# Performance work log

Hardware: AMD Instinct MI355X
Metric: run time of the kernel (lower is better)

## Reference

```python
"""Hybrid streaming-encoder residual block (1 layer).

Parallel token mixers on one RMS-normalised input, merged by per-channel sigmoid gates:
  A: chunked gMLP spatial gating. u * (W_s v + b) over blocks of 128 positions, with a
     chunk-causal (64-frame chunk) lower-block-triangular W_s per channel group.
  B: Griffin recurrent branch. Width-4 causal depthwise conv, then RG-LRU, times a GELU gate.
Then a dense SwiGLU channel mixer and a Gemma-3n style gated per-layer input embedding.
Every sub-layer uses sandwich RMSNorm.

Inputs:  x (BATCH, SEQ, D_MODEL), p (DEPTH, BATCH, SEQ, 256), per-layer weights stacked on DEPTH.
Output:  (BATCH, SEQ, D_MODEL)
"""
import jax, jax.numpy as jnp
from jax import lax

D_MODEL = 1024
BATCH = 8
SEQ = 8192
DEPTH = 1

CHUNK = 64
GMLP_BLOCK = 128
GMLP_WIDTH = D_MODEL
GMLP_GROUPS = 8
GMLP_GROUP_DIM = GMLP_WIDTH // GMLP_GROUPS
LRU_WIDTH = D_MODEL
LRU_HEADS = 16
LRU_HEAD_DIM = LRU_WIDTH // LRU_HEADS
CONV_WIDTH = 4
LRU_C = 8.0
D_FF = ((-(-8 * D_MODEL // 3) + 255) // 256) * 256
PLE_DIM = 256
EPS = 1e-6
SPLITS = (GMLP_WIDTH, 2 * GMLP_WIDTH, 2 * GMLP_WIDTH + LRU_WIDTH,
          2 * GMLP_WIDTH + 2 * LRU_WIDTH, 2 * GMLP_WIDTH + 2 * LRU_WIDTH + D_MODEL)
IN_COLS = 2 * GMLP_WIDTH + 2 * LRU_WIDTH + 2 * D_MODEL


def rms_norm(x, g):
    xf = x.astype(jnp.float32)
    y = xf * lax.rsqrt(jnp.mean(xf * xf, axis=-1, keepdims=True) + EPS)
    return (y * g.astype(jnp.float32)).astype(x.dtype)


def layer_norm(x, g, b):
    xf = x.astype(jnp.float32)
    mu = jnp.mean(xf, axis=-1, keepdims=True)
    var = jnp.mean(jnp.square(xf - mu), axis=-1, keepdims=True)
    y = (xf - mu) * lax.rsqrt(var + EPS)
    return (y * g.astype(jnp.float32) + b.astype(jnp.float32)).astype(x.dtype)


def gmlp_spatial_gate(u, v, ln_g, ln_b, w_s, b_s):
    bsz, seq, _ = v.shape
    n_blk = seq // GMLP_BLOCK
    v = layer_norm(v, ln_g, ln_b)
    vb = v.reshape(bsz, n_blk, GMLP_BLOCK, GMLP_GROUPS, GMLP_GROUP_DIM)
    chunk_id = jnp.arange(GMLP_BLOCK) // CHUNK
    mask = chunk_id[None, :] <= chunk_id[:, None]
    w = jnp.where(mask[None], w_s, jnp.zeros_like(w_s))
    mixed = jnp.einsum('gij,bnjgc->bnigc', w, vb) + b_s.T[None, None, :, :, None]
    return u * mixed.reshape(bsz, seq, GMLP_WIDTH)


def causal_depthwise_conv(x, w, b):
    c = x.shape[-1]
    y = lax.conv_general_dilated(
        x, w[:, None, :].astype(x.dtype), window_strides=(1,),
        padding=[(CONV_WIDTH - 1, 0)],
        dimension_numbers=('NWC', 'WIO', 'NWC'), feature_group_count=c)
    return y + b


def block_diag_linear(x, w, b):
    bsz, seq, _ = x.shape
    xh = x.reshape(bsz, seq, LRU_HEADS, LRU_HEAD_DIM)
    y = jnp.einsum('bshi,hij->bshj', xh, w).reshape(bsz, seq, LRU_WIDTH)
    return y + b


def rg_lru(x, w_r, b_r, w_i, b_i, lam):
    r = jax.nn.sigmoid(block_diag_linear(x, w_r, b_r).astype(jnp.float32))
    i = jax.nn.sigmoid(block_diag_linear(x, w_i, b_i).astype(jnp.float32))
    log_a = -LRU_C * r * jax.nn.softplus(-lam.astype(jnp.float32))
    a = jnp.exp(log_a)
    gated_x = jnp.sqrt(-jnp.expm1(2.0 * log_a)) * (i * x.astype(jnp.float32))

    def combine(left, right):
        a1, h1 = left
        a2, h2 = right
        return a1 * a2, a2 * h1 + h2

    _, h = lax.associative_scan(combine, (a, gated_x), axis=1)
    return h.astype(x.dtype)


def setup_inputs(seed: int = 0) -> dict:
    key = jax.random.key(seed)
    ks = iter(jax.random.split(key, 40))

    def nrm(shape, fan_in):
        return jax.random.normal(next(ks), shape, jnp.float32) * (fan_in ** -0.5)

    def gain(shape):
        return 1.0 + 0.05 * jax.random.normal(next(ks), shape, jnp.float32)

    def bias(shape, scale=0.02):
        return scale * jax.random.normal(next(ks), shape, jnp.float32)

    L = DEPTH
    x = jax.random.normal(next(ks), (BATCH, SEQ, D_MODEL), jnp.float32)
    p = jax.random.normal(next(ks), (L, BATCH, SEQ, PLE_DIM), jnp.float32)
    a0 = jax.random.uniform(next(ks), (L, LRU_WIDTH), jnp.float32, minval=0.9, maxval=0.999)
    s = a0 ** (1.0 / LRU_C)
    lru_lambda = jnp.log(s) - jnp.log1p(-s)
    return {
        "x": x,
        "p": p,
        "norm_mix_pre": gain((L, D_MODEL)),
        "norm_mix_post": gain((L, D_MODEL)),
        "w_in": nrm((L, D_MODEL, IN_COLS), D_MODEL),
        "gmlp_ln_g": gain((L, GMLP_WIDTH)),
        "gmlp_ln_b": bias((L, GMLP_WIDTH)),
        "gmlp_w_s": nrm((L, GMLP_GROUPS, GMLP_BLOCK, GMLP_BLOCK), GMLP_BLOCK),
        "gmlp_b_s": 1.0 + 0.1 * jax.random.normal(next(ks), (L, GMLP_GROUPS, GMLP_BLOCK), jnp.float32),
        "conv_w": nrm((L, CONV_WIDTH, LRU_WIDTH), CONV_WIDTH),
        "conv_b": bias((L, LRU_WIDTH)),
        "lru_w_r": nrm((L, LRU_HEADS, LRU_HEAD_DIM, LRU_HEAD_DIM), LRU_HEAD_DIM),
        "lru_b_r": bias((L, LRU_WIDTH)),
        "lru_w_i": nrm((L, LRU_HEADS, LRU_HEAD_DIM, LRU_HEAD_DIM), LRU_HEAD_DIM),
        "lru_b_i": bias((L, LRU_WIDTH)),
        "lru_lambda": lru_lambda,
        "w_branch_a": nrm((L, GMLP_WIDTH, D_MODEL), GMLP_WIDTH),
        "w_branch_b": nrm((L, LRU_WIDTH, D_MODEL), LRU_WIDTH),
        "w_out": nrm((L, D_MODEL, D_MODEL), D_MODEL),
        "norm_ffn_pre": gain((L, D_MODEL)),
        "norm_ffn_post": gain((L, D_MODEL)),
        "ffn_w_gate": nrm((L, D_MODEL, D_FF), D_MODEL),
        "ffn_w_up": nrm((L, D_MODEL, D_FF), D_MODEL),
        "ffn_w_down": nrm((L, D_FF, D_MODEL), D_FF),
        "norm_ple_pre": gain((L, D_MODEL)),
        "norm_ple_post": gain((L, D_MODEL)),
        "ple_w_in": nrm((L, PLE_DIM, D_MODEL), PLE_DIM),
        "ple_w_gate": nrm((L, D_MODEL, D_MODEL), D_MODEL),
    }


def reference(x, p, norm_mix_pre, norm_mix_post, w_in, gmlp_ln_g, gmlp_ln_b, gmlp_w_s,
              gmlp_b_s, conv_w, conv_b, lru_w_r, lru_b_r, lru_w_i, lru_b_i, lru_lambda,
              w_branch_a, w_branch_b, w_out, norm_ffn_pre, norm_ffn_post, ffn_w_gate,
              ffn_w_up, ffn_w_down, norm_ple_pre, norm_ple_post, ple_w_in, ple_w_gate):
    for l in range(DEPTH):
        h = rms_norm(x, norm_mix_pre[l])
        z = h @ w_in[l]
        u, v, xr, yr, ga, gb = jnp.split(z, SPLITS, axis=-1)
        a_out = gmlp_spatial_gate(jax.nn.gelu(u), jax.nn.gelu(v), gmlp_ln_g[l], gmlp_ln_b[l],
                                  gmlp_w_s[l], gmlp_b_s[l])
        xr = causal_depthwise_conv(xr, conv_w[l], conv_b[l])
        b_out = rg_lru(xr, lru_w_r[l], lru_b_r[l], lru_w_i[l], lru_b_i[l], lru_lambda[l]) * jax.nn.gelu(yr)
        merged = jax.nn.sigmoid(ga) * (a_out @ w_branch_a[l]) + jax.nn.sigmoid(gb) * (b_out @ w_branch_b[l])
        x = x + rms_norm(merged @ w_out[l], norm_mix_post[l])
        h = rms_norm(x, norm_ffn_pre[l])
        f = (jax.nn.silu(h @ ffn_w_gate[l]) * (h @ ffn_w_up[l])) @ ffn_w_down[l]
        x = x + rms_norm(f, norm_ffn_post[l])
        gate = jax.nn.sigmoid(rms_norm(x, norm_ple_pre[l]) @ ple_w_gate[l])
        e = p[l] @ ple_w_in[l]
        x = x + rms_norm(gate * e, norm_ple_post[l])
    return x
```

## Files before the change

### kernel.hip

```cpp
#include <hip/hip_runtime.h>
#include <hip/hip_cooperative_groups.h>
#include <cstdio>
#include <cstdint>
namespace cg = cooperative_groups;
#ifndef REP_MASK
#define REP_MASK 0
#endif
#ifndef MK_ONE
#define MK_ONE 1
#endif
namespace pg8 {
#define PG8_LAS __attribute__((address_space(3)))
typedef unsigned short bf16_t;
typedef short bf16x8 __attribute__((ext_vector_type(8)));
typedef float f32x4 __attribute__((ext_vector_type(4)));
typedef unsigned u32x4 __attribute__((ext_vector_type(4)));
constexpr int BM = 256, BK = 64, HALF = 128, HTB = HALF * BK * 2  , STAGE_BYTES = 8 * HTB, NXCD = 8, WGM = 8;

__host__ __device__ __forceinline__ int lds_byte(int r, int c) { const int st = (r >> 4) * 2 + (c >> 5), rr = r & 15, cc = c & 31, ob = rr * 64 + cc * 2; return st * 1024 + (ob ^ (((ob >> 9) & 1) << 5)); }
__host__ __device__ __forceinline__ void stage_rc(int b, int& R, int& C) { const int st = b / 1024, sb = b % 1024, swz = sb ^ (((sb >> 9) & 1) << 5); R = (st >> 1) * 16 + swz / 64; C = (st & 1) * 32 + (swz % 64) / 2; }
__host__ __device__ __forceinline__ int perm32(int rho) { const int n = rho >> 4, i = rho & 15; return 8 * (i >> 2) + 4 * n + (i & 3); }

struct Unit { int pm, pn; };
struct Gemm { const bf16_t* A; const bf16_t* Bt; int M, N, K, lda; };

struct StaticOrder {
    int nM, nN, nwg, G, c;
    __host__ __device__ void init(int M, int N, int G_, int c_) { nM = M / BM; nN = N / BM; nwg = nM * nN; G = G_; c = c_; }
    __host__ __device__ bool next(int i, Unit& u) const {
        const long L = (long)i * G + c; if (L >= nwg) return false;
        int wgid = (int)L; { const int q = nwg / NXCD, r = nwg % NXCD, xcd = wgid % NXCD, off = wgid / NXCD; wgid = (xcd < r ? xcd * (q + 1) : r * (q + 1) + (xcd - r) * q) + off; }
        const int nig = WGM * nN, gid = wgid / nig, fm = gid * WGM, gsz = (nM - fm) < WGM ? (nM - fm) : WGM;
        u.pm = fm + ((wgid % nig) % gsz); u.pn = (wgid % nig) / gsz; return true;
    }
    __device__ __forceinline__ void a_ready(const Unit&) const {}
    __device__ __forceinline__ void done(const Unit&) const {}
};

__device__ __forceinline__ unsigned cvt_pk_bf16(float lo, float hi) { unsigned r; asm volatile("v_cvt_pk_bf16_f32 %0, %1, %2" : "=v"(r) : "v"(lo), "v"(hi)); return r; }
typedef float f32x2 __attribute__((ext_vector_type(2)));
template <class Epi, class Sched, bool ALIGN_EPI = false, bool SP2 = false>
__device__ __forceinline__ void gemm_phase(PG8_LAS unsigned char* lds, const Gemm g, const Sched& S, const Epi& E) {
    const int tid = threadIdx.x, wid = __builtin_amdgcn_readfirstlane(tid >> 6), lane = tid & 63, wr = wid >> 2, wc = wid & 3, fr = lane & 15, fq = lane >> 4;
    const int K = g.K, nt = K / BK;
    unsigned voffA[2], voffB[2];
#pragma unroll
    for (int i = 0; i < 2; ++i) { int R, C; stage_rc(tid * 16 + i * 8192, R, C); const int Rb = Epi::PERM ? ((R & ~31) + perm32(R & 31)) : R;
        voffA[i] = (unsigned)(R * g.lda + C) * 2u; voffB[i] = (unsigned)(Rb * K + C) * 2u; }
    const size_t kstep = (size_t)(BK * 2);
    const size_t hstepA = (size_t)HALF * g.lda * 2, hstepB = (size_t)HALF * K * 2;
    const size_t tstepA = 2 * hstepA, tstepB = 2 * hstepB;
    const unsigned ldsw = (unsigned)wid * 1024u;
    const int aoff = lds_byte(wr * 64 + fr, fq * 8), boff = lds_byte(wc * 32 + fr, fq * 8);
#define PG8_SA(b, h) (((b) * 2 + (h)) * HTB)
#define PG8_SB(b, h) ((4 + (b) * 2 + (h)) * HTB)
#define PG8_STAGE(bufoff, gbase, voff) do { _Pragma("unroll") for (int _i = 0; _i < 2; ++_i) \
        __builtin_amdgcn_global_load_lds((const unsigned*)((const char*)(gbase) + (voff)[_i]), (PG8_LAS unsigned*)(lds + (bufoff) + ldsw + _i * 8192), 16, 0, 0); } while (0)
#define PG8_LDA(dst, b, h) do { _Pragma("unroll") for (int m = 0; m < 4; ++m) _Pragma("unroll") for (int k = 0; k < 2; ++k) dst[m][k] = *(const PG8_LAS bf16x8*)(lds + PG8_SA(b, h) + aoff + m * 2048 + k * 1024); } while (0)
#define PG8_LDB(dst, b, h) do { _Pragma("unroll") for (int n = 0; n < 2; ++n) _Pragma("unroll") for (int k = 0; k < 2; ++k) dst[n][k] = *(const PG8_LAS bf16x8*)(lds + PG8_SB(b, h) + boff + n * 2048 + k * 1024); } while (0)
#define PG8_MMA(ai, bj, At, Bt) do { __builtin_amdgcn_s_setprio(1); _Pragma("unroll") for (int m = 0; m < 4; ++m) _Pragma("unroll") for (int n = 0; n < 2; ++n) _Pragma("unroll") for (int k = 0; k < 2; ++k) \
        acc[ai][bj][m][n] = __builtin_amdgcn_mfma_f32_16x16x32_bf16(Bt[n][k], At[m][k], acc[ai][bj][m][n], 0, 0, 0); __builtin_amdgcn_s_setprio(0); } while (0)
#define PG8_WAIT_V(n) asm volatile("s_waitcnt vmcnt(" #n ")" ::: "memory")
#define PG8_WAIT_L(n) asm volatile("s_waitcnt lgkmcnt(" #n ")" ::: "memory")
#define PG8_BAR __builtin_amdgcn_s_barrier()
#define PG8_SCHED __builtin_amdgcn_sched_barrier(0)
    Unit cur, nxt; int ui = 0;
    if (!S.next(0, cur)) return;
    f32x4 acc[2][2][4][2];
#pragma unroll
    for (int a = 0; a < 2; ++a)
#pragma unroll
        for (int b = 0; b < 2; ++b)
#pragma unroll
            for (int m = 0; m < 4; ++m)
#pragma unroll
                for (int n = 0; n < 2; ++n) acc[a][b][m][n] = (f32x4){0.f, 0.f, 0.f, 0.f};
    bf16x8 At[4][2], B0[2][2], B1[2][2];
    const char* cA = (const char*)g.A + (size_t)cur.pm * tstepA; const char* cB = (const char*)g.Bt + (size_t)cur.pn * tstepB;
    S.a_ready(cur);
    if constexpr (SP2) {
        PG8_STAGE(PG8_SB(0, 0), cB, voffB); PG8_STAGE(PG8_SB(0, 1), cB + hstepB, voffB); PG8_STAGE(PG8_SA(0, 0), cA, voffA); PG8_STAGE(PG8_SA(0, 1), cA + hstepA, voffA);
        if (wr == 1) PG8_BAR;
        PG8_WAIT_V(2); PG8_BAR;
        PG8_STAGE(PG8_SB(1, 0), cB + kstep, voffB); PG8_STAGE(PG8_SA(1, 0), cA + kstep, voffA); PG8_STAGE(PG8_SB(1, 1), cB + hstepB + kstep, voffB);
        PG8_WAIT_V(6); PG8_BAR;
    } else {
        PG8_STAGE(PG8_SB(0, 0), cB, voffB); PG8_STAGE(PG8_SA(0, 0), cA, voffA); PG8_STAGE(PG8_SB(0, 1), cB + hstepB, voffB); PG8_STAGE(PG8_SA(0, 1), cA + hstepA, voffA);
        if (wr == 1) PG8_BAR;
        PG8_WAIT_V(4); PG8_BAR;
        PG8_STAGE(PG8_SB(1, 0), cB + kstep, voffB); PG8_STAGE(PG8_SA(1, 0), cA + kstep, voffA); PG8_STAGE(PG8_SB(1, 1), cB + hstepB + kstep, voffB);
        PG8_WAIT_V(6); PG8_BAR;
    }
    for (;;) {
        const bool has_next = S.next(ui + 1, nxt);
        const char* nA = has_next ? (const char*)g.A + (size_t)nxt.pm * tstepA : cA; const char* nB = has_next ? (const char*)g.Bt + (size_t)nxt.pn * tstepB : cB;
        for (int t = 0; t < nt; t += 2) {
            const bool last = (t == nt - 2);
            const char* a1 = cA + (size_t)(t + 1) * kstep;
            const char* a2 = last ? nA : cA + (size_t)(t + 2) * kstep; const char* b2 = last ? nB : cB + (size_t)(t + 2) * kstep;
            const char* a3 = a2 + kstep; const char* b3 = b2 + kstep;
            if (last && has_next) S.a_ready(nxt);
            if constexpr (SP2) {
            PG8_LDB(B0, 0, 0); PG8_LDB(B1, 0, 1); PG8_SCHED; PG8_LDA(At, 0, 0); PG8_STAGE(PG8_SA(1, 1), a1 + hstepA, voffA);
            PG8_WAIT_V(8); PG8_WAIT_L(0); PG8_BAR; PG8_MMA(0, 0, At, B0); PG8_MMA(0, 1, At, B1); PG8_BAR; PG8_SCHED;
            PG8_LDA(At, 0, 1); PG8_STAGE(PG8_SB(0, 0), b2, voffB); PG8_STAGE(PG8_SB(0, 1), b2 + hstepB, voffB); PG8_STAGE(PG8_SA(0, 0), a2, voffA);
            PG8_WAIT_V(8); PG8_WAIT_L(0); PG8_BAR; PG8_MMA(1, 0, At, B0); PG8_MMA(1, 1, At, B1); PG8_BAR; PG8_SCHED;
            PG8_LDB(B0, 1, 0); PG8_LDB(B1, 1, 1); PG8_SCHED; PG8_LDA(At, 1, 0); PG8_STAGE(PG8_SA(0, 1), a2 + hstepA, voffA);
            PG8_WAIT_V(8); PG8_WAIT_L(0); PG8_BAR; PG8_MMA(0, 0, At, B0); PG8_MMA(0, 1, At, B1); PG8_BAR; PG8_SCHED;
            PG8_LDA(At, 1, 1); PG8_STAGE(PG8_SB(1, 0), b3, voffB); PG8_STAGE(PG8_SB(1, 1), b3 + hstepB, voffB); PG8_STAGE(PG8_SA(1, 0), a3, voffA);
            PG8_WAIT_V(8); PG8_WAIT_L(0); PG8_BAR; PG8_MMA(1, 0, At, B0); PG8_MMA(1, 1, At, B1); PG8_BAR; PG8_SCHED;
            } else {
            PG8_LDB(B0, 0, 0); PG8_SCHED; PG8_LDA(At, 0, 0); PG8_STAGE(PG8_SA(1, 1), a1 + hstepA, voffA);
            PG8_WAIT_L(8); PG8_BAR; PG8_WAIT_L(0); PG8_MMA(0, 0, At, B0); PG8_BAR; PG8_SCHED;
            PG8_LDB(B1, 0, 1); PG8_STAGE(PG8_SB(0, 0), b2, voffB);
            PG8_BAR; PG8_WAIT_L(0); PG8_MMA(0, 1, At, B1); PG8_BAR;
            PG8_LDA(At, 0, 1); PG8_STAGE(PG8_SA(0, 0), a2, voffA);
            PG8_BAR; PG8_WAIT_L(0); PG8_MMA(1, 0, At, B0); PG8_BAR; PG8_SCHED;
            PG8_STAGE(PG8_SB(0, 1), b2 + hstepB, voffB);
            PG8_WAIT_V(6); PG8_BAR; PG8_MMA(1, 1, At, B1); PG8_BAR;
            PG8_LDB(B0, 1, 0); PG8_SCHED; PG8_LDA(At, 1, 0); PG8_STAGE(PG8_SA(0, 1), a2 + hstepA, voffA);
            PG8_WAIT_L(8); PG8_BAR; PG8_WAIT_L(0); PG8_MMA(0, 0, At, B0); PG8_BAR; PG8_SCHED;
            PG8_LDB(B1, 1, 1); PG8_STAGE(PG8_SB(1, 0), b3, voffB);
            PG8_BAR; PG8_WAIT_L(0); PG8_MMA(0, 1, At, B1); PG8_BAR;
            PG8_LDA(At, 1, 1); PG8_STAGE(PG8_SA(1, 0), a3, voffA);
            PG8_BAR; PG8_WAIT_L(0); PG8_MMA(1, 0, At, B0); PG8_BAR; PG8_SCHED;
            PG8_STAGE(PG8_SB(1, 1), b3 + hstepB, voffB);
            PG8_WAIT_V(6); PG8_BAR; PG8_MMA(1, 1, At, B1); PG8_BAR;
            }
        }
        if constexpr (ALIGN_EPI) { if (wr == 0) PG8_BAR; }
        if constexpr (!Epi::AFTER_DRAIN) { E(acc, cur, wr, wc, fr, fq); S.done(cur); }
        if (!has_next) break;
#pragma unroll
        for (int a = 0; a < 2; ++a)
#pragma unroll
            for (int b = 0; b < 2; ++b)
#pragma unroll
                for (int m = 0; m < 4; ++m)
#pragma unroll
                    for (int n = 0; n < 2; ++n) acc[a][b][m][n] = (f32x4){0.f, 0.f, 0.f, 0.f};
        cur = nxt; cA = nA; cB = nB; ++ui;
        if constexpr (ALIGN_EPI) { if (wr == 1) PG8_BAR; }
    }
    PG8_WAIT_V(0);
    if constexpr (!ALIGN_EPI) { if (wr == 0) PG8_BAR; }
    PG8_BAR;
    if constexpr (Epi::AFTER_DRAIN) { E.fused(acc, cur, wr, wc, fr, fq, lds, wid, lane); S.done(cur); }
#undef PG8_SA
#undef PG8_SB
#undef PG8_STAGE
#undef PG8_LDA
#undef PG8_LDB
#undef PG8_MMA
#undef PG8_WAIT_V
#undef PG8_WAIT_L
#undef PG8_BAR
#undef PG8_SCHED
}
}
using pg8::bf16_t; using pg8::bf16x8; using pg8::f32x4; using pg8::u32x4; using pg8::Unit; using pg8::cvt_pk_bf16;
#define LAS __attribute__((address_space(3)))
typedef unsigned u32x2 __attribute__((ext_vector_type(2)));

constexpr int DM = 1024, BATCH = 8, SEQ = 8192, M = BATCH * SEQ, NIN = 6144, DFF = 2816, NGU = 2 * DFF, PLE = 256, ZLD = 6144;
constexpr float EPS = 1e-6f;
constexpr size_t MiB = 1u << 20;
constexpr size_t WS_WIN = 1 * MiB, WS_WA = 13 * MiB, WS_WB = 15 * MiB, WS_WO = 17 * MiB, WS_WPG = 19 * MiB, WS_WGU = 21 * MiB, WS_WDN = 32 * MiB, WS_WPIN = 38 * MiB;
constexpr size_t WS_WSB = 38 * MiB + 512 * 1024, WS_BIASP = 38 * MiB + 768 * 1024, WS_LRT = 39 * MiB;
constexpr size_t WS_PB = 40 * MiB, WS_H = 72 * MiB, WS_Z = 200 * MiB, WS_ACT = 200 * MiB, WS_F = 552 * MiB, WS_GE = 680 * MiB, WS_END = 968 * MiB;
constexpr int NWAVES = 8, NTHR = 512, LDS_BYTES = 147456;

__device__ __forceinline__ float bf_lo(unsigned w) { return __builtin_bit_cast(float, w << 16); }
__device__ __forceinline__ float bf_hi(unsigned w) { return __builtin_bit_cast(float, w & 0xffff0000u); }
__device__ __forceinline__ float bf1(unsigned short h) { return __builtin_bit_cast(float, ((unsigned)h) << 16); }
__device__ __forceinline__ unsigned short f2bf(float f) { unsigned u = __builtin_bit_cast(unsigned, f); return (unsigned short)((u + 0x7fffu + ((u >> 16) & 1u)) >> 16); }
__device__ __forceinline__ float fsigmoid(float x) { return __builtin_amdgcn_rcpf(1.0f + __builtin_amdgcn_exp2f(-1.4426950408889634f * x)); }
__device__ __forceinline__ float fgelu(float x) { const float u = x * (0.7978845608028654f + 0.035677408136300125f * x * x); return x * __builtin_amdgcn_rcpf(1.0f + __builtin_amdgcn_exp2f(-2.8853900817779268f * u)); }
__device__ __forceinline__ float wave_sum(float v) {
#pragma unroll
    for (int o = 1; o < 64; o <<= 1) v += __shfl_xor(v, o);
    return v;
}

#define EPI_LOOP_BEGIN \
    const int row0 = u.pm * 256 + wr * 64 + fr, col0 = u.pn * 256 + wc * 32 + 8 * fq; \
    _Pragma("unroll") for (int ai = 0; ai < 2; ++ai) _Pragma("unroll") for (int m = 0; m < 4; ++m) { const size_t row = (size_t)(row0 + ai * 128 + m * 16); \
    _Pragma("unroll") for (int bj = 0; bj < 2; ++bj) { const int col = col0 + bj * 128; f32x4 v0 = acc[ai][bj][m][0], v1 = acc[ai][bj][m][1];
#define EPI_LOOP_END } }
__device__ __forceinline__ u32x4 pack8(f32x4 v0, f32x4 v1) { u32x4 w; w.x = cvt_pk_bf16(v0[0], v0[1]); w.y = cvt_pk_bf16(v0[2], v0[3]); w.z = cvt_pk_bf16(v1[0], v1[1]); w.w = cvt_pk_bf16(v1[2], v1[3]); return w; }

struct EpiZ {
    static constexpr bool PERM = true, AFTER_DRAIN = false; bf16_t* Z;
    __device__ __forceinline__ void operator()(const f32x4 (&acc)[2][2][4][2], const Unit& u, int wr, int wc, int fr, int fq) const {
        const int sec = u.pn >> 2; const int mode = (sec == 2) ? 0 : (sec >= 4 ? 2 : 1);
        EPI_LOOP_BEGIN
            if (mode == 1) {
#pragma unroll
                for (int e = 0; e < 4; ++e) { v0[e] = fgelu(v0[e]); v1[e] = fgelu(v1[e]); }
            } else if (mode == 2) {
#pragma unroll
                for (int e = 0; e < 4; ++e) { v0[e] = fsigmoid(v0[e]); v1[e] = fsigmoid(v1[e]); }
            }
            *(u32x4*)(Z + row * ZLD + col) = pack8(v0, v1);
        EPI_LOOP_END
    }
};
struct EpiPlain {
    static constexpr bool PERM = true, AFTER_DRAIN = false; bf16_t* O; int ldc;
    __device__ __forceinline__ void operator()(const f32x4 (&acc)[2][2][4][2], const Unit& u, int wr, int wc, int fr, int fq) const {
        EPI_LOOP_BEGIN
            *(u32x4*)(O + row * ldc + col) = pack8(v0, v1);
        EPI_LOOP_END
    }
};
__device__ __forceinline__ void mul8(f32x4& v0, f32x4& v1, const u32x4 w) { v0[0] *= bf_lo(w.x); v0[1] *= bf_hi(w.x); v0[2] *= bf_lo(w.y); v0[3] *= bf_hi(w.y); v1[0] *= bf_lo(w.z); v1[1] *= bf_hi(w.z); v1[2] *= bf_lo(w.w); v1[3] *= bf_hi(w.w); }
__device__ __forceinline__ void add8(f32x4& v0, f32x4& v1, const u32x4 w) { v0[0] += bf_lo(w.x); v0[1] += bf_hi(w.x); v0[2] += bf_lo(w.y); v0[3] += bf_hi(w.y); v1[0] += bf_lo(w.z); v1[1] += bf_hi(w.z); v1[2] += bf_lo(w.w); v1[3] += bf_hi(w.w); }
template <bool ADD> struct EpiGate {
    static constexpr bool PERM = true, AFTER_DRAIN = false; bf16_t* O; const bf16_t* G; int ld;
    __device__ __forceinline__ void operator()(const f32x4 (&acc)[2][2][4][2], const Unit& u, int wr, int wc, int fr, int fq) const {
        const int row0 = u.pm * 256 + wr * 64 + fr, col0 = u.pn * 256 + wc * 32 + 8 * fq;
#pragma unroll
        for (int ai = 0; ai < 2; ++ai) {
            u32x4 gw[4][2], ow[4][2];
#pragma unroll
            for (int m = 0; m < 4; ++m)
#pragma unroll
                for (int bj = 0; bj < 2; ++bj) { const size_t off = (size_t)(row0 + ai * 128 + m * 16) * ld + col0 + bj * 128; gw[m][bj] = *(const u32x4*)(G + off); if (ADD) ow[m][bj] = *(const u32x4*)(O + off); }
#pragma unroll
            for (int m = 0; m < 4; ++m)
#pragma unroll
                for (int bj = 0; bj < 2; ++bj) { const size_t off = (size_t)(row0 + ai * 128 + m * 16) * ld + col0 + bj * 128; f32x4 v0 = acc[ai][bj][m][0], v1 = acc[ai][bj][m][1];
                    mul8(v0, v1, gw[m][bj]); if (ADD) add8(v0, v1, ow[m][bj]);
                    *(u32x4*)(O + off) = pack8(v0, v1); }
        }
    }
};
struct EpiSwiglu {
    static constexpr bool PERM = true, AFTER_DRAIN = false; bf16_t* O;
    __device__ __forceinline__ void operator()(const f32x4 (&acc)[2][2][4][2], const Unit& u, int wr, int wc, int fr, int fq) const {
        EPI_LOOP_BEGIN
            const int hid = u.pn * 128 + bj * 64 + wc * 16 + 4 * fq; (void)col;
            f32x4 o;
#pragma unroll
            for (int e = 0; e < 4; ++e) o[e] = v0[e] * fsigmoid(v0[e]) * v1[e];
            u32x2 w; w.x = cvt_pk_bf16(o[0], o[1]); w.y = cvt_pk_bf16(o[2], o[3]);
            *(u32x2*)(O + row * DFF + hid) = w;
        EPI_LOOP_END
    }
};
struct EpiSigMul {
    static constexpr bool PERM = true, AFTER_DRAIN = false; bf16_t* O;
    __device__ __forceinline__ void operator()(const f32x4 (&acc)[2][2][4][2], const Unit& u, int wr, int wc, int fr, int fq) const {
        const int row0 = u.pm * 256 + wr * 64 + fr, col0 = u.pn * 256 + wc * 32 + 8 * fq;
#pragma unroll
        for (int ai = 0; ai < 2; ++ai) {
            u32x4 ow[4][2];
#pragma unroll
            for (int m = 0; m < 4; ++m)
#pragma unroll
                for (int bj = 0; bj < 2; ++bj) ow[m][bj] = *(const u32x4*)(O + (size_t)(row0 + ai * 128 + m * 16) * DM + col0 + bj * 128);
#pragma unroll
            for (int m = 0; m < 4; ++m)
#pragma unroll
                for (int bj = 0; bj < 2; ++bj) { f32x4 v0 = acc[ai][bj][m][0], v1 = acc[ai][bj][m][1];
#pragma unroll
                    for (int e = 0; e < 4; ++e) { v0[e] = fsigmoid(v0[e]); v1[e] = fsigmoid(v1[e]); }
                    mul8(v0, v1, ow[m][bj]);
                    *(u32x4*)(O + (size_t)(row0 + ai * 128 + m * 16) * DM + col0 + bj * 128) = pack8(v0, v1); }
        }
    }
};

struct PanelOrder {
    int nN, pm;
    __device__ void init(int N, int pm_) { nN = N / 256; pm = pm_; }
    __device__ bool next(int i, Unit& u) const { if (i >= nN) return false; u.pm = pm; u.pn = i; return true; }
    __device__ __forceinline__ void a_ready(const Unit&) const {}
    __device__ __forceinline__ void done(const Unit&) const {}
};
template <int MODE> __device__ __forceinline__ void transpose_item(const float* W, int K, int N, bf16_t* WT, LAS float* scr, int item, int lane) {
    const int nblk = N / 32, kb = item / nblk, nb = item % nblk, k0 = 64 * kb, n0 = 32 * nb;
#pragma unroll 8
    for (int i = 0; i < 32; ++i) { const int kk = 2 * i + (lane >> 5); scr[kk * 33 + (lane & 31)] = W[(size_t)(k0 + kk) * N + n0 + (lane & 31)]; }
    asm volatile("s_waitcnt lgkmcnt(0)" ::: "memory");
    const int c = lane & 7;
#pragma unroll
    for (int j = 0; j < 4; ++j) { const int n = (lane >> 3) + 8 * j; const LAS float* s = scr + (8 * c) * 33 + n;
        u32x4 o; o.x = cvt_pk_bf16(s[0 * 33], s[1 * 33]); o.y = cvt_pk_bf16(s[2 * 33], s[3 * 33]); o.z = cvt_pk_bf16(s[4 * 33], s[5 * 33]); o.w = cvt_pk_bf16(s[6 * 33], s[7 * 33]);
        const int ng = n0 + n; const int drow = (MODE == 0) ? ng : (256 * (ng >> 7) + 8 * ((ng & 127) >> 2) + (ng & 3) + 4 * (MODE - 1));
        *(u32x4*)(WT + (size_t)drow * K + k0 + 8 * c) = o; }
    asm volatile("s_waitcnt lgkmcnt(0)" ::: "memory");
}

struct Args { const float* in[28]; float* out; unsigned char* ws; int ph_lo, ph_hi; };

__device__ __forceinline__ void prologue(const __attribute__((address_space(4))) Args* ap, LAS unsigned char* lds, int gw, int NGW, int wave, int lane) {
    Args a;
    for (int i = 0; i < 28; ++i) a.in[i] = ap->in[i];
    a.out = ap->out; a.ws = ap->ws;
    unsigned char* ws = a.ws;
    LAS float* scr = (LAS float*)(lds + wave * 16384);
    constexpr int I_IN = 16 * (NIN / 32), I_SQ = 16 * 32, I_GU = 16 * (DFF / 32), I_DN = (DFF / 64) * 32, I_PI = 4 * 32;
    constexpr int NITEMS = I_IN + 4 * I_SQ + 2 * I_GU + I_DN + I_PI;
    for (int it = gw; it < NITEMS; it += NGW) {
        int r = it;
        if (r < I_IN) { transpose_item<0>(a.in[4], DM, NIN, (bf16_t*)(ws + WS_WIN), scr, r, lane); continue; } r -= I_IN;
        if (r < I_SQ) { transpose_item<0>(a.in[16], DM, DM, (bf16_t*)(ws + WS_WA), scr, r, lane); continue; } r -= I_SQ;
        if (r < I_SQ) { transpose_item<0>(a.in[17], DM, DM, (bf16_t*)(ws + WS_WB), scr, r, lane); continue; } r -= I_SQ;
        if (r < I_SQ) { transpose_item<0>(a.in[18], DM, DM, (bf16_t*)(ws + WS_WO), scr, r, lane); continue; } r -= I_SQ;
        if (r < I_SQ) { transpose_item<0>(a.in[27], DM, DM, (bf16_t*)(ws + WS_WPG), scr, r, lane); continue; } r -= I_SQ;
        if (r < I_GU) { transpose_item<1>(a.in[21], DM, DFF, (bf16_t*)(ws + WS_WGU), scr, r, lane); continue; } r -= I_GU;
        if (r < I_GU) { transpose_item<2>(a.in[22], DM, DFF, (bf16_t*)(ws + WS_WGU), scr, r, lane); continue; } r -= I_GU;
        if (r < I_DN) { transpose_item<0>(a.in[23], DFF, DM, (bf16_t*)(ws + WS_WDN), scr, r, lane); continue; } r -= I_DN;
        transpose_item<0>(a.in[26], PLE, DM, (bf16_t*)(ws + WS_WPIN), scr, r, lane);
    }
    const int gt = gw * 64 + lane, NGT = NGW * 64;
    { const float* wsrc = a.in[7]; bf16_t* d = (bf16_t*)(ws + WS_WSB);
      for (int e = gt; e < 8 * 128 * 128; e += NGT) { const int i = (e >> 7) & 127, j = e & 127; d[e] = ((j >> 6) <= (i >> 6)) ? f2bf(wsrc[e]) : (bf16_t)0; } }
    { bf16_t* d = (bf16_t*)(ws + WS_LRT); const float* cw = a.in[9];
      for (int e = gt; e < 2 * 16 * 4 * 64 * 64; e += NGT) { const int c = e & 63, j = (e >> 6) & 63, k = (e >> 12) & 3, hd = (e >> 14) & 15, which = e >> 18;
          const float* src = which ? a.in[13] : a.in[11]; d[e] = f2bf(cw[k * DM + hd * 64 + c] * src[hd * 4096 + c * 64 + j]); } }
    { float* d = (float*)(ws + WS_BIASP); const float* cb = a.in[10];
      for (int e = gt; e < 2 * DM; e += NGT) { const int which = e >> 10, ch = e & 1023, hd = ch >> 6, j = ch & 63; const float* w = (which ? a.in[13] : a.in[11]) + hd * 4096 + j;
          float acc = (which ? a.in[14] : a.in[12])[ch];
          for (int c = 0; c < 64; ++c) acc += cb[hd * 64 + c] * w[c * 64];
          d[e] = acc; }
      for (int e = gt; e < DM; e += NGT) d[2 * DM + e] = 8.0f * 1.4426950408889634f * log1pf(expf(-a.in[15][e])); }
    { const f32x4* src = (const f32x4*)a.in[1]; u32x2* d = (u32x2*)(ws + WS_PB);
      for (int e = gt; e < M * PLE / 4; e += NGT) { const f32x4 v = src[e]; u32x2 w; w.x = cvt_pk_bf16(v[0], v[1]); w.y = cvt_pk_bf16(v[2], v[3]); d[e] = w; } }
    { const float* x = a.in[0]; const float* g = a.in[2]; bf16_t* H = (bf16_t*)(ws + WS_H);
      f32x4 nx[4];
#pragma unroll
      for (int j = 0; j < 4; ++j) nx[j] = *(const f32x4*)(x + (size_t)gw * DM + 256 * j + 4 * lane);
      for (int m = gw; m < M; m += NGW) {
          f32x4 v[4]; float ss = 0.f;
#pragma unroll
          for (int j = 0; j < 4; ++j) { v[j] = nx[j]; ss += (v[j][0] * v[j][0] + v[j][1] * v[j][1]) + (v[j][2] * v[j][2] + v[j][3] * v[j][3]); }
          if (m + NGW < M) {
#pragma unroll
              for (int j = 0; j < 4; ++j) nx[j] = *(const f32x4*)(x + (size_t)(m + NGW) * DM + 256 * j + 4 * lane); }
          const float rs = rsqrtf(wave_sum(ss) * (1.f / DM) + EPS);
#pragma unroll
          for (int j = 0; j < 4; ++j) { const f32x4 gg = *(const f32x4*)(g + 256 * j + 4 * lane); u32x2 w; w.x = cvt_pk_bf16(v[j][0] * rs * gg[0], v[j][1] * rs * gg[1]); w.y = cvt_pk_bf16(v[j][2] * rs * gg[2], v[j][3] * rs * gg[3]);
              *(u32x2*)(H + (size_t)m * DM + 256 * j + 4 * lane) = w; }
      } }
}

template <bool XIN_BF16, bool XOUT_BF16>
__device__ __forceinline__ void norm_pass(const unsigned char* xin, size_t xin_pitch, const bf16_t* y, int ldy, const float* g1, unsigned char* xo, size_t xo_pitch, const float* g2, bf16_t* hn, int wave, int lane) {
    u32x4 yq[2], xb[2]; f32x4 xf[2][2];
#define NP_LOAD(r_) do { _Pragma("unroll") for (int j = 0; j < 2; ++j) { const int c0 = 512 * j + 8 * lane; yq[j] = *(const u32x4*)(y + (size_t)(r_) * ldy + c0); \
        if (XIN_BF16) xb[j] = *(const u32x4*)(xin + (size_t)(r_) * xin_pitch + 2 * c0); \
        else { xf[j][0] = *(const f32x4*)(xin + (size_t)(r_) * xin_pitch + 4 * c0); xf[j][1] = *(const f32x4*)(xin + (size_t)(r_) * xin_pitch + 4 * c0 + 16); } } } while (0)
    NP_LOAD(wave);
    for (int r = wave; r < 256; r += NWAVES) {
        float yv[16], xv[16]; float ss = 0.f;
#pragma unroll
        for (int j = 0; j < 2; ++j) { const u32x4 w = yq[j];
            yv[8 * j + 0] = bf_lo(w.x); yv[8 * j + 1] = bf_hi(w.x); yv[8 * j + 2] = bf_lo(w.y); yv[8 * j + 3] = bf_hi(w.y); yv[8 * j + 4] = bf_lo(w.z); yv[8 * j + 5] = bf_hi(w.z); yv[8 * j + 6] = bf_lo(w.w); yv[8 * j + 7] = bf_hi(w.w);
            if (XIN_BF16) { const u32x4 a = xb[j];
                xv[8 * j + 0] = bf_lo(a.x); xv[8 * j + 1] = bf_hi(a.x); xv[8 * j + 2] = bf_lo(a.y); xv[8 * j + 3] = bf_hi(a.y); xv[8 * j + 4] = bf_lo(a.z); xv[8 * j + 5] = bf_hi(a.z); xv[8 * j + 6] = bf_lo(a.w); xv[8 * j + 7] = bf_hi(a.w);
            } else {
#pragma unroll
                for (int e = 0; e < 4; ++e) { xv[8 * j + e] = xf[j][0][e]; xv[8 * j + 4 + e] = xf[j][1][e]; } } }
        if (r + NWAVES < 256) NP_LOAD(r + NWAVES);
#pragma unroll
        for (int e = 0; e < 16; ++e) ss += yv[e] * yv[e];
        const float rs = rsqrtf(wave_sum(ss) * (1.f / DM) + EPS);
        float s2 = 0.f;
#pragma unroll
        for (int j = 0; j < 2; ++j) { const int c0 = 512 * j + 8 * lane; const f32x4 ga = *(const f32x4*)(g1 + c0), gb = *(const f32x4*)(g1 + c0 + 4);
#pragma unroll
            for (int e = 0; e < 4; ++e) { xv[8 * j + e] += yv[8 * j + e] * rs * ga[e]; xv[8 * j + 4 + e] += yv[8 * j + 4 + e] * rs * gb[e]; }
            if (XOUT_BF16) { *(u32x4*)(xo + (size_t)r * xo_pitch + 2 * c0) = pack8((f32x4){xv[8 * j], xv[8 * j + 1], xv[8 * j + 2], xv[8 * j + 3]}, (f32x4){xv[8 * j + 4], xv[8 * j + 5], xv[8 * j + 6], xv[8 * j + 7]});
#pragma unroll
                for (int e = 0; e < 8; ++e) xv[8 * j + e] = bf1(f2bf(xv[8 * j + e]));
            } else { *(f32x4*)(xo + (size_t)r * xo_pitch + 4 * c0) = (f32x4){xv[8 * j], xv[8 * j + 1], xv[8 * j + 2], xv[8 * j + 3]};
                *(f32x4*)(xo + (size_t)r * xo_pitch + 4 * c0 + 16) = (f32x4){xv[8 * j + 4], xv[8 * j + 5], xv[8 * j + 6], xv[8 * j + 7]}; } }
        if (hn) {
#pragma unroll
            for (int e = 0; e < 16; ++e) s2 += xv[e] * xv[e];
            const float r2 = rsqrtf(wave_sum(s2) * (1.f / DM) + EPS);
#pragma unroll
            for (int j = 0; j < 2; ++j) { const int c0 = 512 * j + 8 * lane; const f32x4 ga = *(const f32x4*)(g2 + c0), gb = *(const f32x4*)(g2 + c0 + 4);
                f32x4 o0, o1;
#pragma unroll
                for (int e = 0; e < 4; ++e) { o0[e] = xv[8 * j + e] * r2 * ga[e]; o1[e] = xv[8 * j + 4 + e] * r2 * gb[e]; }
                *(u32x4*)(hn + (size_t)r * DM + c0) = pack8(o0, o1); }
        }
    }
#undef NP_LOAD
}
#define LDS_BARRIER() do { asm volatile("s_waitcnt lgkmcnt(0)" ::: "memory"); __builtin_amdgcn_s_barrier(); asm volatile("" ::: "memory"); } while (0)
typedef short s16x4 __attribute__((ext_vector_type(4)));
__device__ __forceinline__ void mixerA_unit(LAS unsigned char* lds, int blk, const bf16_t* Z, bf16_t* AO, const bf16_t* WSB, const float* ln_g, const float* ln_b, const float* b_s) {
    const int tid = threadIdx.x, wave = __builtin_amdgcn_readfirstlane(tid >> 6), lane = tid & 63, fr = lane & 15, fq = lane >> 4;
    LAS float* st = (LAS float*)lds;
    LAS bf16_t* Wl = (LAS bf16_t*)(lds + 1024);
    LAS bf16_t* Vn = Wl + 128 * 136;
    const size_t row0 = (size_t)blk * 128;
    const int cc = tid & 15;
    u32x4 wq[4], vq[2][4]; f32x4 lg0, lg1, lb0, lb1; u32x2 uq[2][8]; float bsv[2][8];
#define MA_LOAD_V(g, slot) do { _Pragma("unroll") for (int it = 0; it < 4; ++it) vq[slot][it] = *(const u32x4*)(Z + (row0 + (tid >> 4) + 32 * it) * ZLD + 1024 + (g) * 128 + cc * 8); } while (0)
#define MA_LOAD_W(g) do { _Pragma("unroll") for (int it = 0; it < 4; ++it) { const int q = tid + 512 * it; wq[it] = *(const u32x4*)(WSB + (g) * 16384 + (q >> 4) * 128 + (q & 15) * 8); } \
        lg0 = *(const f32x4*)(ln_g + (g) * 128 + cc * 8); lg1 = *(const f32x4*)(ln_g + (g) * 128 + cc * 8 + 4); lb0 = *(const f32x4*)(ln_b + (g) * 128 + cc * 8); lb1 = *(const f32x4*)(ln_b + (g) * 128 + cc * 8 + 4); } while (0)
#define MA_LOAD_U(g, slot) do { _Pragma("unroll") for (int it = 0; it < 8; ++it) { uq[slot][it] = *(const u32x2*)(Z + (row0 + 16 * it + fr) * ZLD + (g) * 128 + 16 * wave + 4 * fq); bsv[slot][it] = b_s[(g) * 128 + 16 * it + fr]; } } while (0)
    MA_LOAD_V(0, 0); MA_LOAD_W(0); MA_LOAD_V(1, 1); MA_LOAD_U(0, 0);
#pragma unroll 8
    for (int rr = 0; rr < 16; ++rr) {
        const int r = 16 * wave + rr; const bf16_t* vp = Z + (row0 + r) * ZLD + 1024 + lane * 16;
        const u32x4 w0 = *(const u32x4*)vp, w1 = *(const u32x4*)(vp + 8);
        float f[16] = {bf_lo(w0.x), bf_hi(w0.x), bf_lo(w0.y), bf_hi(w0.y), bf_lo(w0.z), bf_hi(w0.z), bf_lo(w0.w), bf_hi(w0.w), bf_lo(w1.x), bf_hi(w1.x), bf_lo(w1.y), bf_hi(w1.y), bf_lo(w1.z), bf_hi(w1.z), bf_lo(w1.w), bf_hi(w1.w)};
        float s = 0.f, q = 0.f;
#pragma unroll
        for (int e = 0; e < 16; ++e) { s += f[e]; q += f[e] * f[e]; }
#pragma unroll
        for (int o = 1; o < 64; o <<= 1) { s += __shfl_xor(s, o); q += __shfl_xor(q, o); }
        const float mean = s * (1.f / 1024.f); const float var = fmaxf(q * (1.f / 1024.f) - mean * mean, 0.f);
        if (lane == 0) { st[2 * r] = mean; st[2 * r + 1] = rsqrtf(var + EPS); }
    }
    LDS_BARRIER();
    const unsigned vaddr = (unsigned)(uintptr_t)(Vn + (8 * fq + (fr >> 2)) * 136 + 16 * wave + 4 * (fr & 3));
    for (int g2 = 0; g2 < 8; g2 += 2) {
        { constexpr int SLOT = 0; const int g = g2;
#pragma unroll
        for (int it = 0; it < 4; ++it) { const int q = tid + 512 * it; *(LAS u32x4*)(Wl + (q >> 4) * 136 + (q & 15) * 8) = wq[it]; }
#pragma unroll
        for (int it = 0; it < 4; ++it) { const int j = (tid >> 4) + 32 * it; const u32x4 w = vq[SLOT][it]; const float mu = st[2 * j], rs = st[2 * j + 1];
            const f32x4 o0 = (f32x4){(bf_lo(w.x) - mu) * rs * lg0[0] + lb0[0], (bf_hi(w.x) - mu) * rs * lg0[1] + lb0[1], (bf_lo(w.y) - mu) * rs * lg0[2] + lb0[2], (bf_hi(w.y) - mu) * rs * lg0[3] + lb0[3]};
            const f32x4 o1 = (f32x4){(bf_lo(w.z) - mu) * rs * lg1[0] + lb1[0], (bf_hi(w.z) - mu) * rs * lg1[1] + lb1[1], (bf_lo(w.w) - mu) * rs * lg1[2] + lb1[2], (bf_hi(w.w) - mu) * rs * lg1[3] + lb1[3]};
            *(LAS u32x4*)(Vn + j * 136 + cc * 8) = pack8(o0, o1); }
        LDS_BARRIER();
        if (g < 7) { MA_LOAD_W(g + 1); MA_LOAD_U(g + 1, 1 - SLOT); }
        if (g < 6) MA_LOAD_V(g + 2, SLOT);
        s16x4 t00, t01, t10, t11, t20, t21, t30, t31;
        asm volatile("ds_read_b64_tr_b16 %0, %8\n\tds_read_b64_tr_b16 %1, %8 offset:1088\n\tds_read_b64_tr_b16 %2, %8 offset:8704\n\tds_read_b64_tr_b16 %3, %8 offset:9792\n\t"
                     "ds_read_b64_tr_b16 %4, %8 offset:17408\n\tds_read_b64_tr_b16 %5, %8 offset:18496\n\tds_read_b64_tr_b16 %6, %8 offset:26112\n\tds_read_b64_tr_b16 %7, %8 offset:27200\n\ts_waitcnt lgkmcnt(0)"
                     : "=&v"(t00), "=&v"(t01), "=&v"(t10), "=&v"(t11), "=&v"(t20), "=&v"(t21), "=&v"(t30), "=&v"(t31) : "v"(vaddr) : "memory");
        bf16x8 avk[4];
        avk[0] = __builtin_shufflevector(t00, t01, 0, 1, 2, 3, 4, 5, 6, 7); avk[1] = __builtin_shufflevector(t10, t11, 0, 1, 2, 3, 4, 5, 6, 7);
        avk[2] = __builtin_shufflevector(t20, t21, 0, 1, 2, 3, 4, 5, 6, 7); avk[3] = __builtin_shufflevector(t30, t31, 0, 1, 2, 3, 4, 5, 6, 7);
        f32x4 acc[8];
#pragma unroll
        for (int it = 0; it < 8; ++it) acc[it] = (f32x4){0.f, 0.f, 0.f, 0.f};
#pragma unroll
        for (int k = 0; k < 4; ++k) {
#pragma unroll
            for (int it = 0; it < 8; ++it) { if (it < 4 && k >= 2) continue;
                const bf16x8 bv = *(const LAS bf16x8*)(Wl + (16 * it + fr) * 136 + 32 * k + 8 * fq);
                acc[it] = __builtin_amdgcn_mfma_f32_16x16x32_bf16(avk[k], bv, acc[it], 0, 0, 0); } }
#pragma unroll
        for (int it = 0; it < 8; ++it) { const float bs = bsv[SLOT][it]; const u32x2 uw = uq[SLOT][it];
            u32x2 o; o.x = cvt_pk_bf16(bf_lo(uw.x) * (acc[it][0] + bs), bf_hi(uw.x) * (acc[it][1] + bs)); o.y = cvt_pk_bf16(bf_lo(uw.y) * (acc[it][2] + bs), bf_hi(uw.y) * (acc[it][3] + bs));
            *(u32x2*)(AO + (row0 + 16 * it + fr) * DM + g * 128 + 16 * wave + 4 * fq) = o; }
        LDS_BARRIER();
        }
        { constexpr int SLOT = 1; const int g = g2 + 1;
#pragma unroll
        for (int it = 0; it < 4; ++it) { const int q = tid + 512 * it; *(LAS u32x4*)(Wl + (q >> 4) * 136 + (q & 15) * 8) = wq[it]; }
#pragma unroll
        for (int it = 0; it < 4; ++it) { const int j = (tid >> 4) + 32 * it; const u32x4 w = vq[SLOT][it]; const float mu = st[2 * j], rs = st[2 * j + 1];
            const f32x4 o0 = (f32x4){(bf_lo(w.x) - mu) * rs * lg0[0] + lb0[0], (bf_hi(w.x) - mu) * rs * lg0[1] + lb0[1], (bf_lo(w.y) - mu) * rs * lg0[2] + lb0[2], (bf_hi(w.y) - mu) * rs * lg0[3] + lb0[3]};
            const f32x4 o1 = (f32x4){(bf_lo(w.z) - mu) * rs * lg1[0] + lb1[0], (bf_hi(w.z) - mu) * rs * lg1[1] + lb1[1], (bf_lo(w.w) - mu) * rs * lg1[2] + lb1[2], (bf_hi(w.w) - mu) * rs * lg1[3] + lb1[3]};
            *(LAS u32x4*)(Vn + j * 136 + cc * 8) = pack8(o0, o1); }
        LDS_BARRIER();
        if (g < 7) { MA_LOAD_W(g + 1); MA_LOAD_U(g + 1, 1 - SLOT); }
        if (g < 6) MA_LOAD_V(g + 2, SLOT);
        s16x4 t00, t01, t10, t11, t20, t21, t30, t31;
        asm volatile("ds_read_b64_tr_b16 %0, %8\n\tds_read_b64_tr_b16 %1, %8 offset:1088\n\tds_read_b64_tr_b16 %2, %8 offset:8704\n\tds_read_b64_tr_b16 %3, %8 offset:9792\n\t"
                     "ds_read_b64_tr_b16 %4, %8 offset:17408\n\tds_read_b64_tr_b16 %5, %8 offset:18496\n\tds_read_b64_tr_b16 %6, %8 offset:26112\n\tds_read_b64_tr_b16 %7, %8 offset:27200\n\ts_waitcnt lgkmcnt(0)"
                     : "=&v"(t00), "=&v"(t01), "=&v"(t10), "=&v"(t11), "=&v"(t20), "=&v"(t21), "=&v"(t30), "=&v"(t31) : "v"(vaddr) : "memory");
        bf16x8 avk[4];
        avk[0] = __builtin_shufflevector(t00, t01, 0, 1, 2, 3, 4, 5, 6, 7); avk[1] = __builtin_shufflevector(t10, t11, 0, 1, 2, 3, 4, 5, 6, 7);
        avk[2] = __builtin_shufflevector(t20, t21, 0, 1, 2, 3, 4, 5, 6, 7); avk[3] = __builtin_shufflevector(t30, t31, 0, 1, 2, 3, 4, 5, 6, 7);
        f32x4 acc[8];
#pragma unroll
        for (int it = 0; it < 8; ++it) acc[it] = (f32x4){0.f, 0.f, 0.f, 0.f};
#pragma unroll
        for (int k = 0; k < 4; ++k) {
#pragma unroll
            for (int it = 0; it < 8; ++it) { if (it < 4 && k >= 2) continue;
                const bf16x8 bv = *(const LAS bf16x8*)(Wl + (16 * it + fr) * 136 + 32 * k + 8 * fq);
                acc[it] = __builtin_amdgcn_mfma_f32_16x16x32_bf16(avk[k], bv, acc[it], 0, 0, 0); } }
#pragma unroll
        for (int it = 0; it < 8; ++it) { const float bs = bsv[SLOT][it]; const u32x2 uw = uq[SLOT][it];
            u32x2 o; o.x = cvt_pk_bf16(bf_lo(uw.x) * (acc[it][0] + bs), bf_hi(uw.x) * (acc[it][1] + bs)); o.y = cvt_pk_bf16(bf_lo(uw.y) * (acc[it][2] + bs), bf_hi(uw.y) * (acc[it][3] + bs));
            *(u32x2*)(AO + (row0 + 16 * it + fr) * DM + g * 128 + 16 * wave + 4 * fq) = o; }
        LDS_BARRIER();
        }
    }
#undef MA_LOAD_V
#undef MA_LOAD_W
#undef MA_LOAD_U
}

typedef float f32x16 __attribute__((ext_vector_type(16)));
__device__ __forceinline__ void mixerB_unit(LAS unsigned char* lds, int unit, const bf16_t* Z, bf16_t* BO, const bf16_t* LRT, const float* BIASP, const float* conv_w, const float* conv_b) {
    const int tid = threadIdx.x, wave = __builtin_amdgcn_readfirstlane(tid >> 6), lane = tid & 63, l31 = lane & 31, hh = lane >> 5;
    const int b = unit >> 5, hd = (unit >> 1) & 15, half = unit & 1, ch0 = hd * 64, jo = half * 32;
    const int tt = wave & 3, which = __builtin_amdgcn_readfirstlane((wave >> 2) & 1);
    constexpr int NT = SEQ / 128;
    LAS bf16_t* xrl = (LAS bf16_t*)lds;
    LAS float* cwl = (LAS float*)(lds + 18944);
    LAS float* axb = (LAS float*)(lds + 19968);
    LAS float* sA = (LAS float*)(lds + 93696);
    LAS float* sH = sA + 512;
    LAS float* cry = sH + 512;
    LAS bf16_t* gyl = (LAS bf16_t*)(lds + 98304);
    LAS bf16_t* ol = gyl + 4096;
    if (tid < 128) cwl[tid] = conv_w[(tid >> 5) * DM + ch0 + jo + (tid & 31)];
    else if (tid < 192) { const int wq = (tid - 128) >> 5, ch = ch0 + jo + (tid & 31); cwl[128 + (tid - 128)] = BIASP[wq * DM + ch]; cwl[192 + (tid - 128)] = wq ? conv_b[ch] : BIASP[2 * DM + ch]; }
    if (tid < 64) cry[tid] = 0.f;
    bf16x8 wf[16];
#pragma unroll
    for (int ks = 0; ks < 16; ++ks) wf[ks] = *(const bf16x8*)(LRT + ((size_t)((which * 16 + hd) * 4 + (ks >> 2)) * 64 + jo + l31) * 64 + 16 * (ks & 3) + 8 * hh);
    const LAS float* bsl = cwl + 128 + which * 32; const LAS float* c2l = cwl + 192 + which * 32;
    const int sc = tid & 31, seg = tid >> 5;
    const bf16_t* xbase = Z + ((size_t)b * SEQ + (tid >> 3)) * ZLD + 2048 + ch0 + (tid & 7) * 8;
    const bf16_t* gbase = Z + ((size_t)b * SEQ + (tid >> 2)) * ZLD + 3072 + ch0 + jo + (tid & 3) * 8;
    bf16_t* obase = BO + ((size_t)b * SEQ + (tid >> 2)) * DM + ch0 + jo + (tid & 3) * 8;
    u32x4 rq0, rq1, hq, gq;
#define MB_LOAD_RAW(tile) do { const bf16_t* xp_ = xbase + (size_t)(tile) * 128 * ZLD; rq0 = *(const u32x4*)xp_; rq1 = *(const u32x4*)(xp_ + (size_t)64 * ZLD); \
        hq = (u32x4){0u, 0u, 0u, 0u}; if (tid < 24 && (tile) > 0) hq = *(const u32x4*)(xp_ - (ptrdiff_t)3 * ZLD); } while (0)
#define MB_STORE_RAW() do { *(LAS u32x4*)(xrl + (3 + (tid >> 3)) * 72 + (tid & 7) * 8) = rq0; *(LAS u32x4*)(xrl + (67 + (tid >> 3)) * 72 + (tid & 7) * 8) = rq1; \
        if (tid < 24) *(LAS u32x4*)(xrl + (tid >> 3) * 72 + (tid & 7) * 8) = hq; } while (0)
#define MB_LOAD_GY(tile) do { gq = *(const u32x4*)(gbase + (size_t)(tile) * 128 * ZLD); } while (0)
#define MB_COMPUTE(p) do { LAS float* dst_ = axb + (p) * 9216 + which * 4608; const int t_ = 32 * tt + l31; \
        f32x16 acc_; _Pragma("unroll") for (int e_ = 0; e_ < 16; ++e_) acc_[e_] = 0.f; \
        _Pragma("unroll") for (int ks = 0; ks < 16; ++ks) { const bf16x8 xb_ = *(const LAS bf16x8*)(xrl + (t_ + (ks >> 2)) * 72 + 16 * (ks & 3) + 8 * hh); \
            acc_ = __builtin_amdgcn_mfma_f32_32x32x16_bf16(wf[ks], xb_, acc_, 0, 0, 0); } \
        if (which == 0) { \
            _Pragma("unroll") for (int i = 0; i < 4; ++i) { f32x4 o_; const f32x4 bs_ = *(const LAS f32x4*)(bsl + 8 * i + 4 * hh), c2_ = *(const LAS f32x4*)(c2l + 8 * i + 4 * hh); \
                _Pragma("unroll") for (int j = 0; j < 4; ++j) o_[j] = __builtin_amdgcn_exp2f(-c2_[j] * fsigmoid(acc_[4 * i + j] + bs_[j])); \
                *(LAS f32x4*)(dst_ + t_ * 36 + 8 * i + 4 * hh) = o_; } \
        } else { \
            _Pragma("unroll") for (int i = 0; i < 4; ++i) { f32x4 xc_ = *(const LAS f32x4*)(c2l + 8 * i + 4 * hh); const f32x4 bs_ = *(const LAS f32x4*)(bsl + 8 * i + 4 * hh); \
                _Pragma("unroll") for (int k = 0; k < 4; ++k) { const u32x2 w_ = *(const LAS u32x2*)(xrl + (t_ + k) * 72 + jo + 8 * i + 4 * hh); const f32x4 cw_ = *(const LAS f32x4*)(cwl + k * 32 + 8 * i + 4 * hh); \
                    xc_[0] += cw_[0] * bf_lo(w_.x); xc_[1] += cw_[1] * bf_hi(w_.x); xc_[2] += cw_[2] * bf_lo(w_.y); xc_[3] += cw_[3] * bf_hi(w_.y); } \
                f32x4 o_; \
                _Pragma("unroll") for (int j = 0; j < 4; ++j) o_[j] = fsigmoid(acc_[4 * i + j] + bs_[j]) * xc_[j]; \
                *(LAS f32x4*)(dst_ + t_ * 36 + 8 * i + 4 * hh) = o_; } \
        } } while (0)
    MB_LOAD_RAW(0); MB_LOAD_GY(0);
    MB_STORE_RAW();
    LDS_BARRIER();
    MB_LOAD_RAW(1);
    MB_COMPUTE(0);
    LDS_BARRIER();
    for (int tile = 0; tile < NT; ++tile) {
        if (tile + 1 < NT) MB_STORE_RAW();
        *(LAS u32x4*)(gyl + (tid >> 2) * 32 + (tid & 3) * 8) = gq;
        if (tile > 0) *(u32x4*)(obase + (size_t)(tile - 1) * 128 * DM) = *(const LAS u32x4*)(ol + (tid >> 2) * 32 + (tid & 3) * 8);
        const LAS float* al = axb + (tile & 1) * 9216; const LAS float* gi = al + 4608;
        float a8[8], g8[8]; float A = 1.f, Hh = 0.f;
#pragma unroll
        for (int s = 0; s < 8; ++s) { const float av = al[(8 * seg + s) * 36 + sc]; a8[s] = av; g8[s] = __builtin_amdgcn_sqrtf(fmaxf(1.0f - av * av, 0.f)) * gi[(8 * seg + s) * 36 + sc]; A *= av; Hh = av * Hh + g8[s]; }
        sA[seg * 32 + sc] = A; sH[seg * 32 + sc] = Hh;
        LDS_BARRIER();
        if (tile + 2 < NT) MB_LOAD_RAW(tile + 2);
        if (tile + 1 < NT) { MB_LOAD_GY(tile + 1); MB_COMPUTE((tile + 1) & 1); }
        float h = cry[(tile & 1) * 32 + sc];
#pragma unroll
        for (int s = 0; s < 15; ++s) { const float As = sA[s * 32 + sc], Hs = sH[s * 32 + sc]; h = (s < seg) ? As * h + Hs : h; }
#pragma unroll
        for (int s = 0; s < 8; ++s) { h = a8[s] * h + g8[s]; ol[(8 * seg + s) * 32 + sc] = f2bf(h * bf1(gyl[(8 * seg + s) * 32 + sc])); }
        if (seg == 15) cry[((tile + 1) & 1) * 32 + sc] = h;
        LDS_BARRIER();
    }
    *(u32x4*)(obase + (size_t)(NT - 1) * 128 * DM) = *(const LAS u32x4*)(ol + (tid >> 2) * 32 + (tid & 3) * 8);
#undef MB_LOAD_RAW
#undef MB_STORE_RAW
#undef MB_LOAD_GY
#undef MB_COMPUTE
}

__device__ __forceinline__ void grid_barrier(unsigned* bar) {
    asm volatile("s_waitcnt vmcnt(0)" ::: "memory");
    __syncthreads();
    if (threadIdx.x == 0) {
        __builtin_amdgcn_fence(__ATOMIC_RELEASE, "agent");
        const unsigned G = gridDim.x;
        const unsigned old = __hip_atomic_fetch_add(bar, 1u, __ATOMIC_RELAXED, __HIP_MEMORY_SCOPE_AGENT);
        const unsigned target = (old / G + 1u) * G;
        while (__hip_atomic_load(bar, __ATOMIC_RELAXED, __HIP_MEMORY_SCOPE_AGENT) < target) __builtin_amdgcn_s_sleep(2);
        __builtin_amdgcn_fence(__ATOMIC_ACQUIRE, "agent");
        asm volatile("s_waitcnt vmcnt(0)" ::: "memory");
    }
    __syncthreads();
}
typedef const __attribute__((address_space(4))) Args* KArgs;
__device__ __forceinline__ KArgs kargs() {
#if defined(__HIP_DEVICE_COMPILE__)
    auto p0 = __builtin_amdgcn_kernarg_segment_ptr(); KArgs p = (KArgs)p0; asm volatile("" : "+s"(p)); return p;
#else
    return nullptr;
#endif
}
constexpr int NPHASE = 12;
__global__ void __launch_bounds__(NTHR, 2) fwd_kernel(Args args) {
    extern __shared__ __attribute__((aligned(16))) unsigned char lds_raw[];
    LAS unsigned char* lds = (LAS unsigned char*)lds_raw;
    const int lo = args.ph_lo, hi = args.ph_hi;
#define IN(k) (lo <= (k) && (k) < hi)
#define SEAM(k) do { if (IN(k) && IN((k) + 1)) { if ((k) == 0) cg::this_grid().sync(); else grid_barrier((unsigned*)kargs()->ws); } } while (0)
#define PH KArgs ka = kargs(); unsigned char* ws = ka->ws; bf16_t* Z = (bf16_t*)(ws + WS_Z); bf16_t* H = (bf16_t*)(ws + WS_H); const int G = gridDim.x, bx = blockIdx.x; (void)Z; (void)H; (void)G; (void)bx;
#define WV const int lane = threadIdx.x & 63, wave = __builtin_amdgcn_readfirstlane(threadIdx.x >> 6);
    typedef pg8::StaticOrder SO;
    typedef PanelOrder PO;
    if (IN(0)) { PH WV prologue(ka, lds, bx * NWAVES + wave, G * NWAVES, wave, lane); __syncthreads(); }
    SEAM(0);
    if (IN(1)) { PH pg8::Gemm g{H, (const bf16_t*)(ws + WS_WIN), M, NIN, DM, DM}; SO S; S.init(M, NIN, G, bx); EpiZ E{Z};
        pg8::gemm_phase<EpiZ, SO, true, true>(lds, g, S, E); }
    SEAM(1);
    if (IN(2)) { PH mixerB_unit(lds, ((((bx >> 4) << 3) | (bx & 7)) << 1) | ((bx >> 3) & 1), Z, (bf16_t*)ka->out + (size_t)M * DM, (const bf16_t*)(ws + WS_LRT), (const float*)(ws + WS_BIASP), ka->in[9], ka->in[10]); }
    if (IN(3)) { PH for (int u = bx; u < M / 128; u += G) mixerA_unit(lds, u, Z, (bf16_t*)ka->out, (const bf16_t*)(ws + WS_WSB), ka->in[5], ka->in[6], ka->in[8]); }
    SEAM(3);
    if (IN(4)) { PH
        { SO S; S.init(M, DM, G, bx); pg8::Gemm g{(const bf16_t*)ka->out, (const bf16_t*)(ws + WS_WA), M, DM, DM, DM}; EpiGate<false> E{Z + 1024, Z + 4096, ZLD}; pg8::gemm_phase<EpiGate<false>, SO, true, true>(lds, g, S, E); }
        __syncthreads();
        { SO S; S.init(M, DM, G, bx); pg8::Gemm g{(const bf16_t*)ka->out + (size_t)M * DM, (const bf16_t*)(ws + WS_WB), M, DM, DM, DM}; EpiGate<true> E{Z + 1024, Z + 5120, ZLD}; pg8::gemm_phase<EpiGate<true>, SO, true, true>(lds, g, S, E); }
        __syncthreads();
    }
    SEAM(4);
    if (IN(5)) { PH PO S; S.init(DM, bx); pg8::Gemm g{Z + 1024, (const bf16_t*)(ws + WS_WO), M, DM, DM, ZLD}; EpiPlain E{Z + 2048, ZLD}; pg8::gemm_phase<EpiPlain, PO, true, true>(lds, g, S, E); __syncthreads(); }
    if (IN(6)) { PH WV norm_pass<false, true>((const unsigned char*)(ka->in[0] + (size_t)bx * 256 * DM), (size_t)DM * 4, Z + (size_t)bx * 256 * ZLD + 2048, ZLD, ka->in[3], (unsigned char*)ka->out + ((size_t)bx << 20), (size_t)DM * 2, ka->in[19], H + (size_t)bx * 256 * DM, wave, lane); }
    SEAM(6);
    if (IN(7)) { PH pg8::Gemm g{H, (const bf16_t*)(ws + WS_WGU), M, NGU, DM, DM}; SO S; S.init(M, NGU, G, bx); EpiSwiglu E{(bf16_t*)(ws + WS_ACT)};
        pg8::gemm_phase<EpiSwiglu, SO, true, true>(lds, g, S, E); }
    SEAM(7);
    if (IN(8)) { PH pg8::Gemm g{(const bf16_t*)(ws + WS_ACT), (const bf16_t*)(ws + WS_WDN), M, DM, DFF, DFF}; SO S; S.init(M, DM, G, bx); EpiPlain E{(bf16_t*)(ws + WS_F), DM};
        pg8::gemm_phase<EpiPlain, SO, true, true>(lds, g, S, E); }
    SEAM(8);
    if (IN(9)) { PH WV bf16_t* F = (bf16_t*)(ws + WS_F) + (size_t)bx * 256 * DM; norm_pass<true, true>((const unsigned char*)ka->out + ((size_t)bx << 20), (size_t)DM * 2, F, DM, ka->in[20], (unsigned char*)F, (size_t)DM * 2, ka->in[24], H + (size_t)bx * 256 * DM, wave, lane); __syncthreads(); }
    if (IN(10)) { PH
        { PO S; S.init(DM, bx); pg8::Gemm g{(const bf16_t*)(ws + WS_PB), (const bf16_t*)(ws + WS_WPIN), M, DM, PLE, PLE}; EpiPlain E{(bf16_t*)(ws + WS_GE), DM}; pg8::gemm_phase<EpiPlain, PO, true, true>(lds, g, S, E); }
        __syncthreads();
        { PO S; S.init(DM, bx); pg8::Gemm g{H, (const bf16_t*)(ws + WS_WPG), M, DM, DM, DM}; EpiSigMul E{(bf16_t*)(ws + WS_GE)}; pg8::gemm_phase<EpiSigMul, PO, true, true>(lds, g, S, E); }
        __syncthreads();
    }
    if (IN(11)) { PH WV norm_pass<true, false>((const unsigned char*)(ws + WS_F) + (size_t)bx * 256 * DM * 2, (size_t)DM * 2, (const bf16_t*)(ws + WS_GE) + (size_t)bx * 256 * DM, DM, ka->in[25], (unsigned char*)(ka->out + (size_t)bx * 256 * DM), (size_t)DM * 4, nullptr, nullptr, wave, lane); }
#undef PH
#undef WV
#undef IN
#undef SEAM
}

extern "C" void kernel_launch(void* const* d_in, const int* in_sizes, int n_in, void* d_out, int out_size, void* d_ws, size_t ws_size, hipStream_t stream) {
    static int grid = 0;
    if (grid == 0) {
        if (n_in != 28 || in_sizes[0] != M * DM || out_size != M * DM || ws_size < WS_END) { fprintf(stderr, "kernel_launch: unexpected shapes (n_in %d, in0 %d, out %d, ws %zu)\n", n_in, n_in > 0 ? in_sizes[0] : -1, out_size, ws_size); grid = -1; return; }
        int dev = 0, cus = 0, per_cu = 0;
        if (hipGetDevice(&dev) != hipSuccess || hipDeviceGetAttribute(&cus, hipDeviceAttributeMultiprocessorCount, dev) != hipSuccess) { grid = -1; return; }
        if (hipFuncSetAttribute((const void*)fwd_kernel, hipFuncAttributeMaxDynamicSharedMemorySize, LDS_BYTES) != hipSuccess) { fprintf(stderr, "kernel_launch: hipFuncSetAttribute failed\n"); grid = -1; return; }
        if (hipOccupancyMaxActiveBlocksPerMultiprocessor(&per_cu, (const void*)fwd_kernel, NTHR, LDS_BYTES) != hipSuccess || per_cu < 1) { fprintf(stderr, "kernel_launch: occupancy query says %d\n", per_cu); per_cu = 1; }
        (void)hipGetLastError();
        grid = cus * 1;
        if (grid != M / 256) { fprintf(stderr, "kernel_launch: built for a 256-CU device (one workgroup per 256-row panel); got %d CUs\n", cus); grid = -1; return; }
    }
    if (grid < 0) return;
    if (hipMemsetAsync(d_ws, 0, 256, stream) != hipSuccess) { fprintf(stderr, "kernel_launch: memset failed\n"); return; }
    Args a{};
    for (int i = 0; i < 28; ++i) a.in[i] = (const float*)d_in[i];
    a.out = (float*)d_out; a.ws = (unsigned char*)d_ws;
#if MK_ONE
    a.ph_lo = 0; a.ph_hi = NPHASE;
    void* kargs[] = {&a};
    hipError_t e = hipLaunchCooperativeKernel((const void*)fwd_kernel, dim3(grid), dim3(NTHR), kargs, LDS_BYTES, stream);
    if (e != hipSuccess) fprintf(stderr, "kernel_launch: cooperative launch failed: %s (grid %d)\n", hipGetErrorString(e), grid);
#else
    for (int k = 0; k < NPHASE; ++k) for (int rep = 0; rep < 1 + ((REP_MASK >> k) & 1); ++rep) { a.ph_lo = k; a.ph_hi = k + 1; hipLaunchKernelGGL(fwd_kernel, dim3(grid), dim3(NTHR), LDS_BYTES, stream, a); }
#endif
}
```

Baseline: 3.278 ms.

## Split Z into per-section planes and restructure mixer kernels and prologue loads

```diff
diff --git a/kernel.hip b/kernel.hip
--- a/kernel.hip
+++ b/kernel.hip
@@ -162,7 +162,8 @@
 #define LAS __attribute__((address_space(3)))
 typedef unsigned u32x2 __attribute__((ext_vector_type(2)));
 
-constexpr int DM = 1024, BATCH = 8, SEQ = 8192, M = BATCH * SEQ, NIN = 6144, DFF = 2816, NGU = 2 * DFF, PLE = 256, ZLD = 6144;
+constexpr int DM = 1024, BATCH = 8, SEQ = 8192, M = BATCH * SEQ, NIN = 6144, DFF = 2816, NGU = 2 * DFF, PLE = 256, ZLD = 1024;
+constexpr size_t ZSEC = (size_t)M * 1024;
 constexpr float EPS = 1e-6f;
 constexpr size_t MiB = 1u << 20;
 constexpr size_t WS_WIN = 1 * MiB, WS_WA = 13 * MiB, WS_WB = 15 * MiB, WS_WO = 17 * MiB, WS_WPG = 19 * MiB, WS_WGU = 21 * MiB, WS_WDN = 32 * MiB, WS_WPIN = 38 * MiB;
@@ -192,7 +193,7 @@
 struct EpiZ {
     static constexpr bool PERM = true, AFTER_DRAIN = false; bf16_t* Z;
     __device__ __forceinline__ void operator()(const f32x4 (&acc)[2][2][4][2], const Unit& u, int wr, int wc, int fr, int fq) const {
-        const int sec = u.pn >> 2; const int mode = (sec == 2) ? 0 : (sec >= 4 ? 2 : 1);
+        const int sec = u.pn >> 2; const int mode = (sec == 2) ? 0 : (sec >= 4 ? 2 : 1); bf16_t* Zs = Z + (size_t)sec * ZSEC;
         EPI_LOOP_BEGIN
             if (mode == 1) {
 #pragma unroll
@@ -201,7 +202,7 @@
 #pragma unroll
                 for (int e = 0; e < 4; ++e) { v0[e] = fsigmoid(v0[e]); v1[e] = fsigmoid(v1[e]); }
             }
-            *(u32x4*)(Z + row * ZLD + col) = pack8(v0, v1);
+            *(u32x4*)(Zs + row * ZLD + (col & 1023)) = pack8(v0, v1);
         EPI_LOOP_END
     }
 };
@@ -280,8 +281,11 @@
 };
 template <int MODE> __device__ __forceinline__ void transpose_item(const float* W, int K, int N, bf16_t* WT, LAS float* scr, int item, int lane) {
     const int nblk = N / 32, kb = item / nblk, nb = item % nblk, k0 = 64 * kb, n0 = 32 * nb;
-#pragma unroll 8
-    for (int i = 0; i < 32; ++i) { const int kk = 2 * i + (lane >> 5); scr[kk * 33 + (lane & 31)] = W[(size_t)(k0 + kk) * N + n0 + (lane & 31)]; }
+    float tv[32];
+#pragma unroll
+    for (int i = 0; i < 32; ++i) tv[i] = W[(size_t)(k0 + 2 * i + (lane >> 5)) * N + n0 + (lane & 31)];
+#pragma unroll
+    for (int i = 0; i < 32; ++i) scr[(2 * i + (lane >> 5)) * 33 + (lane & 31)] = tv[i];
     asm volatile("s_waitcnt lgkmcnt(0)" ::: "memory");
     const int c = lane & 7;
 #pragma unroll
@@ -321,27 +325,30 @@
       for (int e = gt; e < 2 * 16 * 4 * 64 * 64; e += NGT) { const int c = e & 63, j = (e >> 6) & 63, k = (e >> 12) & 3, hd = (e >> 14) & 15, which = e >> 18;
           const float* src = which ? a.in[13] : a.in[11]; d[e] = f2bf(cw[k * DM + hd * 64 + c] * src[hd * 4096 + c * 64 + j]); } }
     { float* d = (float*)(ws + WS_BIASP); const float* cb = a.in[10];
-      for (int e = gt; e < 2 * DM; e += NGT) { const int which = e >> 10, ch = e & 1023, hd = ch >> 6, j = ch & 63; const float* w = (which ? a.in[13] : a.in[11]) + hd * 4096 + j;
-          float acc = (which ? a.in[14] : a.in[12])[ch];
-          for (int c = 0; c < 64; ++c) acc += cb[hd * 64 + c] * w[c * 64];
-          d[e] = acc; }
+      for (int e = gw; e < 2 * DM; e += NGW) { const int which = e >> 10, ch = e & 1023, hd = ch >> 6, j = ch & 63; const float* w = (which ? a.in[13] : a.in[11]) + hd * 4096 + j;
+          const float part = wave_sum(cb[hd * 64 + lane] * w[lane * 64]);
+          if (lane == 0) d[e] = (which ? a.in[14] : a.in[12])[ch] + part; }
       for (int e = gt; e < DM; e += NGT) d[2 * DM + e] = 8.0f * 1.4426950408889634f * log1pf(expf(-a.in[15][e])); }
     { const f32x4* src = (const f32x4*)a.in[1]; u32x2* d = (u32x2*)(ws + WS_PB);
-      for (int e = gt; e < M * PLE / 4; e += NGT) { const f32x4 v = src[e]; u32x2 w; w.x = cvt_pk_bf16(v[0], v[1]); w.y = cvt_pk_bf16(v[2], v[3]); d[e] = w; } }
+      for (int e = gt; e < M * PLE / 4; e += 4 * NGT) { f32x4 v[4];
+#pragma unroll
+          for (int i = 0; i < 4; ++i) v[i] = src[e + i * NGT < M * PLE / 4 ? e + i * NGT : e];
+#pragma unroll
+          for (int i = 0; i < 4; ++i) if (e + i * NGT < M * PLE / 4) { u32x2 w; w.x = cvt_pk_bf16(v[i][0], v[i][1]); w.y = cvt_pk_bf16(v[i][2], v[i][3]); d[e + i * NGT] = w; } } }
     { const float* x = a.in[0]; const float* g = a.in[2]; bf16_t* H = (bf16_t*)(ws + WS_H);
-      f32x4 nx[4];
-#pragma unroll
-      for (int j = 0; j < 4; ++j) nx[j] = *(const f32x4*)(x + (size_t)gw * DM + 256 * j + 4 * lane);
+      f32x4 nx[4], gq[4];
+#pragma unroll
+      for (int j = 0; j < 4; ++j) { gq[j] = *(const f32x4*)(g + 256 * j + 4 * lane); nx[j] = *(const f32x4*)(x + (size_t)gw * DM + 256 * j + 4 * lane); }
       for (int m = gw; m < M; m += NGW) {
           f32x4 v[4]; float ss = 0.f;
 #pragma unroll
           for (int j = 0; j < 4; ++j) { v[j] = nx[j]; ss += (v[j][0] * v[j][0] + v[j][1] * v[j][1]) + (v[j][2] * v[j][2] + v[j][3] * v[j][3]); }
-          if (m + NGW < M) {
-#pragma unroll
-              for (int j = 0; j < 4; ++j) nx[j] = *(const f32x4*)(x + (size_t)(m + NGW) * DM + 256 * j + 4 * lane); }
+          { const int mn = m + NGW < M ? m + NGW : m;
+#pragma unroll
+              for (int j = 0; j < 4; ++j) nx[j] = *(const f32x4*)(x + (size_t)mn * DM + 256 * j + 4 * lane); }
           const float rs = rsqrtf(wave_sum(ss) * (1.f / DM) + EPS);
 #pragma unroll
-          for (int j = 0; j < 4; ++j) { const f32x4 gg = *(const f32x4*)(g + 256 * j + 4 * lane); u32x2 w; w.x = cvt_pk_bf16(v[j][0] * rs * gg[0], v[j][1] * rs * gg[1]); w.y = cvt_pk_bf16(v[j][2] * rs * gg[2], v[j][3] * rs * gg[3]);
+          for (int j = 0; j < 4; ++j) { const f32x4 gg = gq[j]; u32x2 w; w.x = cvt_pk_bf16(v[j][0] * rs * gg[0], v[j][1] * rs * gg[1]); w.y = cvt_pk_bf16(v[j][2] * rs * gg[2], v[j][3] * rs * gg[3]);
               *(u32x2*)(H + (size_t)m * DM + 256 * j + 4 * lane) = w; }
       } }
 }
@@ -349,6 +356,10 @@
 template <bool XIN_BF16, bool XOUT_BF16>
 __device__ __forceinline__ void norm_pass(const unsigned char* xin, size_t xin_pitch, const bf16_t* y, int ldy, const float* g1, unsigned char* xo, size_t xo_pitch, const float* g2, bf16_t* hn, int wave, int lane) {
     u32x4 yq[2], xb[2]; f32x4 xf[2][2];
+    f32x4 G1[2][2], G2[2][2];
+#pragma unroll
+    for (int j = 0; j < 2; ++j) { const int c0 = 512 * j + 8 * lane; G1[j][0] = *(const f32x4*)(g1 + c0); G1[j][1] = *(const f32x4*)(g1 + c0 + 4);
+        if (g2) { G2[j][0] = *(const f32x4*)(g2 + c0); G2[j][1] = *(const f32x4*)(g2 + c0 + 4); } else { G2[j][0] = G1[j][0]; G2[j][1] = G1[j][1]; } }
 #define NP_LOAD(r_) do { _Pragma("unroll") for (int j = 0; j < 2; ++j) { const int c0 = 512 * j + 8 * lane; yq[j] = *(const u32x4*)(y + (size_t)(r_) * ldy + c0); \
         if (XIN_BF16) xb[j] = *(const u32x4*)(xin + (size_t)(r_) * xin_pitch + 2 * c0); \
         else { xf[j][0] = *(const f32x4*)(xin + (size_t)(r_) * xin_pitch + 4 * c0); xf[j][1] = *(const f32x4*)(xin + (size_t)(r_) * xin_pitch + 4 * c0 + 16); } } } while (0)
@@ -363,13 +374,13 @@
             } else {
 #pragma unroll
                 for (int e = 0; e < 4; ++e) { xv[8 * j + e] = xf[j][0][e]; xv[8 * j + 4 + e] = xf[j][1][e]; } } }
-        if (r + NWAVES < 256) NP_LOAD(r + NWAVES);
+        NP_LOAD(r + NWAVES < 256 ? r + NWAVES : r);
 #pragma unroll
         for (int e = 0; e < 16; ++e) ss += yv[e] * yv[e];
         const float rs = rsqrtf(wave_sum(ss) * (1.f / DM) + EPS);
         float s2 = 0.f;
 #pragma unroll
-        for (int j = 0; j < 2; ++j) { const int c0 = 512 * j + 8 * lane; const f32x4 ga = *(const f32x4*)(g1 + c0), gb = *(const f32x4*)(g1 + c0 + 4);
+        for (int j = 0; j < 2; ++j) { const int c0 = 512 * j + 8 * lane; const f32x4 ga = G1[j][0], gb = G1[j][1];
 #pragma unroll
             for (int e = 0; e < 4; ++e) { xv[8 * j + e] += yv[8 * j + e] * rs * ga[e]; xv[8 * j + 4 + e] += yv[8 * j + 4 + e] * rs * gb[e]; }
             if (XOUT_BF16) { *(u32x4*)(xo + (size_t)r * xo_pitch + 2 * c0) = pack8((f32x4){xv[8 * j], xv[8 * j + 1], xv[8 * j + 2], xv[8 * j + 3]}, (f32x4){xv[8 * j + 4], xv[8 * j + 5], xv[8 * j + 6], xv[8 * j + 7]});
@@ -382,7 +393,7 @@
             for (int e = 0; e < 16; ++e) s2 += xv[e] * xv[e];
             const float r2 = rsqrtf(wave_sum(s2) * (1.f / DM) + EPS);
 #pragma unroll
-            for (int j = 0; j < 2; ++j) { const int c0 = 512 * j + 8 * lane; const f32x4 ga = *(const f32x4*)(g2 + c0), gb = *(const f32x4*)(g2 + c0 + 4);
+            for (int j = 0; j < 2; ++j) { const int c0 = 512 * j + 8 * lane; const f32x4 ga = G2[j][0], gb = G2[j][1];
                 f32x4 o0, o1;
 #pragma unroll
                 for (int e = 0; e < 4; ++e) { o0[e] = xv[8 * j + e] * r2 * ga[e]; o1[e] = xv[8 * j + 4 + e] * r2 * gb[e]; }
@@ -400,15 +411,14 @@
     LAS bf16_t* Vn = Wl + 128 * 136;
     const size_t row0 = (size_t)blk * 128;
     const int cc = tid & 15;
-    u32x4 wq[4], vq[2][4]; f32x4 lg0, lg1, lb0, lb1; u32x2 uq[2][8]; float bsv[2][8];
-#define MA_LOAD_V(g, slot) do { _Pragma("unroll") for (int it = 0; it < 4; ++it) vq[slot][it] = *(const u32x4*)(Z + (row0 + (tid >> 4) + 32 * it) * ZLD + 1024 + (g) * 128 + cc * 8); } while (0)
-#define MA_LOAD_W(g) do { _Pragma("unroll") for (int it = 0; it < 4; ++it) { const int q = tid + 512 * it; wq[it] = *(const u32x4*)(WSB + (g) * 16384 + (q >> 4) * 128 + (q & 15) * 8); } \
+    u32x4 wq[4], vq[4]; f32x4 lg0, lg1, lb0, lb1;
+#define MA_PREFETCH(g) do { _Pragma("unroll") for (int it = 0; it < 4; ++it) { const int q = tid + 512 * it; wq[it] = *(const u32x4*)(WSB + (g) * 16384 + (q >> 4) * 128 + (q & 15) * 8); \
+        vq[it] = *(const u32x4*)(Z + (row0 + (tid >> 4) + 32 * it) * ZLD + ZSEC + (g) * 128 + cc * 8); } \
         lg0 = *(const f32x4*)(ln_g + (g) * 128 + cc * 8); lg1 = *(const f32x4*)(ln_g + (g) * 128 + cc * 8 + 4); lb0 = *(const f32x4*)(ln_b + (g) * 128 + cc * 8); lb1 = *(const f32x4*)(ln_b + (g) * 128 + cc * 8 + 4); } while (0)
-#define MA_LOAD_U(g, slot) do { _Pragma("unroll") for (int it = 0; it < 8; ++it) { uq[slot][it] = *(const u32x2*)(Z + (row0 + 16 * it + fr) * ZLD + (g) * 128 + 16 * wave + 4 * fq); bsv[slot][it] = b_s[(g) * 128 + 16 * it + fr]; } } while (0)
-    MA_LOAD_V(0, 0); MA_LOAD_W(0); MA_LOAD_V(1, 1); MA_LOAD_U(0, 0);
+    MA_PREFETCH(0);
 #pragma unroll 8
     for (int rr = 0; rr < 16; ++rr) {
-        const int r = 16 * wave + rr; const bf16_t* vp = Z + (row0 + r) * ZLD + 1024 + lane * 16;
+        const int r = 16 * wave + rr; const bf16_t* vp = Z + (row0 + r) * ZLD + ZSEC + lane * 16;
         const u32x4 w0 = *(const u32x4*)vp, w1 = *(const u32x4*)(vp + 8);
         float f[16] = {bf_lo(w0.x), bf_hi(w0.x), bf_lo(w0.y), bf_hi(w0.y), bf_lo(w0.z), bf_hi(w0.z), bf_lo(w0.w), bf_hi(w0.w), bf_lo(w1.x), bf_hi(w1.x), bf_lo(w1.y), bf_hi(w1.y), bf_lo(w1.z), bf_hi(w1.z), bf_lo(w1.w), bf_hi(w1.w)};
         float s = 0.f, q = 0.f;
@@ -421,18 +431,20 @@
     }
     LDS_BARRIER();
     const unsigned vaddr = (unsigned)(uintptr_t)(Vn + (8 * fq + (fr >> 2)) * 136 + 16 * wave + 4 * (fr & 3));
-    for (int g2 = 0; g2 < 8; g2 += 2) {
-        { constexpr int SLOT = 0; const int g = g2;
+    for (int g = 0; g < 8; ++g) {
 #pragma unroll
         for (int it = 0; it < 4; ++it) { const int q = tid + 512 * it; *(LAS u32x4*)(Wl + (q >> 4) * 136 + (q & 15) * 8) = wq[it]; }
 #pragma unroll
-        for (int it = 0; it < 4; ++it) { const int j = (tid >> 4) + 32 * it; const u32x4 w = vq[SLOT][it]; const float mu = st[2 * j], rs = st[2 * j + 1];
+        for (int it = 0; it < 4; ++it) { const int j = (tid >> 4) + 32 * it; const u32x4 w = vq[it]; const float mu = st[2 * j], rs = st[2 * j + 1];
             const f32x4 o0 = (f32x4){(bf_lo(w.x) - mu) * rs * lg0[0] + lb0[0], (bf_hi(w.x) - mu) * rs * lg0[1] + lb0[1], (bf_lo(w.y) - mu) * rs * lg0[2] + lb0[2], (bf_hi(w.y) - mu) * rs * lg0[3] + lb0[3]};
             const f32x4 o1 = (f32x4){(bf_lo(w.z) - mu) * rs * lg1[0] + lb1[0], (bf_hi(w.z) - mu) * rs * lg1[1] + lb1[1], (bf_lo(w.w) - mu) * rs * lg1[2] + lb1[2], (bf_hi(w.w) - mu) * rs * lg1[3] + lb1[3]};
             *(LAS u32x4*)(Vn + j * 136 + cc * 8) = pack8(o0, o1); }
         LDS_BARRIER();
-        if (g < 7) { MA_LOAD_W(g + 1); MA_LOAD_U(g + 1, 1 - SLOT); }
-        if (g < 6) MA_LOAD_V(g + 2, SLOT);
+        u32x2 uq[8]; float bsv[8];
+#pragma unroll
+        for (int it = 0; it < 8; ++it) { uq[it] = *(const u32x2*)(Z + (row0 + 16 * it + fr) * ZLD + g * 128 + 16 * wave + 4 * fq); bsv[it] = b_s[g * 128 + 16 * it + fr]; }
+        asm volatile("" ::: "memory");
+        MA_PREFETCH(g < 7 ? g + 1 : 7);
         s16x4 t00, t01, t10, t11, t20, t21, t30, t31;
         asm volatile("ds_read_b64_tr_b16 %0, %8\n\tds_read_b64_tr_b16 %1, %8 offset:1088\n\tds_read_b64_tr_b16 %2, %8 offset:8704\n\tds_read_b64_tr_b16 %3, %8 offset:9792\n\t"
                      "ds_read_b64_tr_b16 %4, %8 offset:17408\n\tds_read_b64_tr_b16 %5, %8 offset:18496\n\tds_read_b64_tr_b16 %6, %8 offset:26112\n\tds_read_b64_tr_b16 %7, %8 offset:27200\n\ts_waitcnt lgkmcnt(0)"
@@ -450,128 +462,96 @@
                 const bf16x8 bv = *(const LAS bf16x8*)(Wl + (16 * it + fr) * 136 + 32 * k + 8 * fq);
                 acc[it] = __builtin_amdgcn_mfma_f32_16x16x32_bf16(avk[k], bv, acc[it], 0, 0, 0); } }
 #pragma unroll
-        for (int it = 0; it < 8; ++it) { const float bs = bsv[SLOT][it]; const u32x2 uw = uq[SLOT][it];
+        for (int it = 0; it < 8; ++it) { const float bs = bsv[it]; const u32x2 uw = uq[it];
             u32x2 o; o.x = cvt_pk_bf16(bf_lo(uw.x) * (acc[it][0] + bs), bf_hi(uw.x) * (acc[it][1] + bs)); o.y = cvt_pk_bf16(bf_lo(uw.y) * (acc[it][2] + bs), bf_hi(uw.y) * (acc[it][3] + bs));
             *(u32x2*)(AO + (row0 + 16 * it + fr) * DM + g * 128 + 16 * wave + 4 * fq) = o; }
         LDS_BARRIER();
-        }
-        { constexpr int SLOT = 1; const int g = g2 + 1;
-#pragma unroll
-        for (int it = 0; it < 4; ++it) { const int q = tid + 512 * it; *(LAS u32x4*)(Wl + (q >> 4) * 136 + (q & 15) * 8) = wq[it]; }
-#pragma unroll
-        for (int it = 0; it < 4; ++it) { const int j = (tid >> 4) + 32 * it; const u32x4 w = vq[SLOT][it]; const float mu = st[2 * j], rs = st[2 * j + 1];
-            const f32x4 o0 = (f32x4){(bf_lo(w.x) - mu) * rs * lg0[0] + lb0[0], (bf_hi(w.x) - mu) * rs * lg0[1] + lb0[1], (bf_lo(w.y) - mu) * rs * lg0[2] + lb0[2], (bf_hi(w.y) - mu) * rs * lg0[3] + lb0[3]};
-            const f32x4 o1 = (f32x4){(bf_lo(w.z) - mu) * rs * lg1[0] + lb1[0], (bf_hi(w.z) - mu) * rs * lg1[1] + lb1[1], (bf_lo(w.w) - mu) * rs * lg1[2] + lb1[2], (bf_hi(w.w) - mu) * rs * lg1[3] + lb1[3]};
-            *(LAS u32x4*)(Vn + j * 136 + cc * 8) = pack8(o0, o1); }
-        LDS_BARRIER();
-        if (g < 7) { MA_LOAD_W(g + 1); MA_LOAD_U(g + 1, 1 - SLOT); }
-        if (g < 6) MA_LOAD_V(g + 2, SLOT);
-        s16x4 t00, t01, t10, t11, t20, t21, t30, t31;
-        asm volatile("ds_read_b64_tr_b16 %0, %8\n\tds_read_b64_tr_b16 %1, %8 offset:1088\n\tds_read_b64_tr_b16 %2, %8 offset:8704\n\tds_read_b64_tr_b16 %3, %8 offset:9792\n\t"
-                     "ds_read_b64_tr_b16 %4, %8 offset:17408\n\tds_read_b64_tr_b16 %5, %8 offset:18496\n\tds_read_b64_tr_b16 %6, %8 offset:26112\n\tds_read_b64_tr_b16 %7, %8 offset:27200\n\ts_waitcnt lgkmcnt(0)"
-                     : "=&v"(t00), "=&v"(t01), "=&v"(t10), "=&v"(t11), "=&v"(t20), "=&v"(t21), "=&v"(t30), "=&v"(t31) : "v"(vaddr) : "memory");
-        bf16x8 avk[4];
-        avk[0] = __builtin_shufflevector(t00, t01, 0, 1, 2, 3, 4, 5, 6, 7); avk[1] = __builtin_shufflevector(t10, t11, 0, 1, 2, 3, 4, 5, 6, 7);
-        avk[2] = __builtin_shufflevector(t20, t21, 0, 1, 2, 3, 4, 5, 6, 7); avk[3] = __builtin_shufflevector(t30, t31, 0, 1, 2, 3, 4, 5, 6, 7);
-        f32x4 acc[8];
-#pragma unroll
-        for (int it = 0; it < 8; ++it) acc[it] = (f32x4){0.f, 0.f, 0.f, 0.f};
-#pragma unroll
-        for (int k = 0; k < 4; ++k) {
-#pragma unroll
-            for (int it = 0; it < 8; ++it) { if (it < 4 && k >= 2) continue;
-                const bf16x8 bv = *(const LAS bf16x8*)(Wl + (16 * it + fr) * 136 + 32 * k + 8 * fq);
-                acc[it] = __builtin_amdgcn_mfma_f32_16x16x32_bf16(avk[k], bv, acc[it], 0, 0, 0); } }
-#pragma unroll
-        for (int it = 0; it < 8; ++it) { const float bs = bsv[SLOT][it]; const u32x2 uw = uq[SLOT][it];
-            u32x2 o; o.x = cvt_pk_bf16(bf_lo(uw.x) * (acc[it][0] + bs), bf_hi(uw.x) * (acc[it][1] + bs)); o.y = cvt_pk_bf16(bf_lo(uw.y) * (acc[it][2] + bs), bf_hi(uw.y) * (acc[it][3] + bs));
-            *(u32x2*)(AO + (row0 + 16 * it + fr) * DM + g * 128 + 16 * wave + 4 * fq) = o; }
-        LDS_BARRIER();
-        }
-    }
-#undef MA_LOAD_V
-#undef MA_LOAD_W
-#undef MA_LOAD_U
+    }
+#undef MA_PREFETCH
 }
 
 typedef float f32x16 __attribute__((ext_vector_type(16)));
 __device__ __forceinline__ void mixerB_unit(LAS unsigned char* lds, int unit, const bf16_t* Z, bf16_t* BO, const bf16_t* LRT, const float* BIASP, const float* conv_w, const float* conv_b) {
     const int tid = threadIdx.x, wave = __builtin_amdgcn_readfirstlane(tid >> 6), lane = tid & 63, l31 = lane & 31, hh = lane >> 5;
     const int b = unit >> 5, hd = (unit >> 1) & 15, half = unit & 1, ch0 = hd * 64, jo = half * 32;
-    const int tt = wave & 3, which = __builtin_amdgcn_readfirstlane((wave >> 2) & 1);
+    const bool is_c = wave < 4;
     constexpr int NT = SEQ / 128;
-    LAS bf16_t* xrl = (LAS bf16_t*)lds;
-    LAS float* cwl = (LAS float*)(lds + 18944);
-    LAS float* axb = (LAS float*)(lds + 19968);
-    LAS float* sA = (LAS float*)(lds + 93696);
-    LAS float* sH = sA + 512;
-    LAS float* cry = sH + 512;
-    LAS bf16_t* gyl = (LAS bf16_t*)(lds + 98304);
-    LAS bf16_t* ol = gyl + 4096;
+    LAS bf16_t* wl = (LAS bf16_t*)lds;
+    LAS bf16_t* xrl = (LAS bf16_t*)(lds + 36864);
+    LAS float* cwl = (LAS float*)(lds + 74592);
+    LAS float* alb = (LAS float*)(lds + 75616);
+    LAS float* gil = (LAS float*)(lds + 112480);
+    LAS float* sA = (LAS float*)(lds + 130912);
+    LAS float* sH = sA + 256;
+    LAS float* cry = sH + 256;
+#pragma unroll
+    for (int it = 0; it < 4; ++it) { const int q = tid + 512 * it, row = q >> 3, c8 = q & 7, gate = row >> 7, k = (row >> 5) & 3, j = row & 31;
+        *(LAS u32x4*)(wl + row * 72 + c8 * 8) = *(const u32x4*)(LRT + ((size_t)((gate * 16 + hd) * 4 + k) * 64 + jo + j) * 64 + c8 * 8); }
     if (tid < 128) cwl[tid] = conv_w[(tid >> 5) * DM + ch0 + jo + (tid & 31)];
     else if (tid < 192) { const int wq = (tid - 128) >> 5, ch = ch0 + jo + (tid & 31); cwl[128 + (tid - 128)] = BIASP[wq * DM + ch]; cwl[192 + (tid - 128)] = wq ? conv_b[ch] : BIASP[2 * DM + ch]; }
     if (tid < 64) cry[tid] = 0.f;
-    bf16x8 wf[16];
-#pragma unroll
-    for (int ks = 0; ks < 16; ++ks) wf[ks] = *(const bf16x8*)(LRT + ((size_t)((which * 16 + hd) * 4 + (ks >> 2)) * 64 + jo + l31) * 64 + 16 * (ks & 3) + 8 * hh);
-    const LAS float* bsl = cwl + 128 + which * 32; const LAS float* c2l = cwl + 192 + which * 32;
-    const int sc = tid & 31, seg = tid >> 5;
-    const bf16_t* xbase = Z + ((size_t)b * SEQ + (tid >> 3)) * ZLD + 2048 + ch0 + (tid & 7) * 8;
-    const bf16_t* gbase = Z + ((size_t)b * SEQ + (tid >> 2)) * ZLD + 3072 + ch0 + jo + (tid & 3) * 8;
-    bf16_t* obase = BO + ((size_t)b * SEQ + (tid >> 2)) * DM + ch0 + jo + (tid & 3) * 8;
-    u32x4 rq0, rq1, hq, gq;
-#define MB_LOAD_RAW(tile) do { const bf16_t* xp_ = xbase + (size_t)(tile) * 128 * ZLD; rq0 = *(const u32x4*)xp_; rq1 = *(const u32x4*)(xp_ + (size_t)64 * ZLD); \
-        hq = (u32x4){0u, 0u, 0u, 0u}; if (tid < 24 && (tile) > 0) hq = *(const u32x4*)(xp_ - (ptrdiff_t)3 * ZLD); } while (0)
-#define MB_STORE_RAW() do { *(LAS u32x4*)(xrl + (3 + (tid >> 3)) * 72 + (tid & 7) * 8) = rq0; *(LAS u32x4*)(xrl + (67 + (tid >> 3)) * 72 + (tid & 7) * 8) = rq1; \
-        if (tid < 24) *(LAS u32x4*)(xrl + (tid >> 3) * 72 + (tid & 7) * 8) = hq; } while (0)
-#define MB_LOAD_GY(tile) do { gq = *(const u32x4*)(gbase + (size_t)(tile) * 128 * ZLD); } while (0)
-#define MB_COMPUTE(p) do { LAS float* dst_ = axb + (p) * 9216 + which * 4608; const int t_ = 32 * tt + l31; \
+    const int sid = tid & 255, sc = sid & 31, seg = sid >> 5;
+    const bf16_t* xbase = Z + ((size_t)b * SEQ + (sid >> 3)) * ZLD + 2 * ZSEC + ch0 + (sid & 7) * 8;
+    const bf16_t* xhalo = Z + ((size_t)b * SEQ + (sid < 24 ? (sid >> 3) : 0)) * ZLD + 2 * ZSEC + ch0 + (sid & 7) * 8 - (ptrdiff_t)3 * ZLD;
+    const bf16_t* gbase = Z + ((size_t)b * SEQ + 16 * seg) * ZLD + 3 * ZSEC + ch0 + jo + sc;
+    bf16_t* obase = BO + ((size_t)b * SEQ + 16 * seg) * DM + ch0 + jo + sc;
+    u32x4 rq[4], hq; unsigned gy[16];
+#define MB_LOAD_RAW(tile) do { const bf16_t* xp_ = xbase + (size_t)(tile) * 128 * ZLD; _Pragma("unroll") for (int it = 0; it < 4; ++it) rq[it] = *(const u32x4*)(xp_ + (size_t)(32 * it) * ZLD); \
+        hq = *(const u32x4*)(xhalo + (size_t)((tile) > 0 ? (tile) : 1) * 128 * ZLD); } while (0)
+#define MB_STORE_RAW(buf) do { LAS bf16_t* xd_ = xrl + (buf) * 9432; _Pragma("unroll") for (int it = 0; it < 4; ++it) *(LAS u32x4*)(xd_ + (3 + (sid >> 3) + 32 * it) * 72 + (sid & 7) * 8) = rq[it]; \
+        if (sid < 24) *(LAS u32x4*)(xd_ + (sid >> 3) * 72 + (sid & 7) * 8) = hq; } while (0)
+#define MB_LOAD_GY(tile) do { _Pragma("unroll") for (int s_ = 0; s_ < 16; ++s_) gy[s_] = (unsigned)gbase[((size_t)(tile) * 128 + s_) * ZLD]; } while (0)
+#define MB_GATE(GATE, buf, dst) do { const LAS bf16_t* xs_ = xrl + (buf) * 9432; const int t_ = 32 * wave + l31; \
         f32x16 acc_; _Pragma("unroll") for (int e_ = 0; e_ < 16; ++e_) acc_[e_] = 0.f; \
-        _Pragma("unroll") for (int ks = 0; ks < 16; ++ks) { const bf16x8 xb_ = *(const LAS bf16x8*)(xrl + (t_ + (ks >> 2)) * 72 + 16 * (ks & 3) + 8 * hh); \
-            acc_ = __builtin_amdgcn_mfma_f32_32x32x16_bf16(wf[ks], xb_, acc_, 0, 0, 0); } \
-        if (which == 0) { \
-            _Pragma("unroll") for (int i = 0; i < 4; ++i) { f32x4 o_; const f32x4 bs_ = *(const LAS f32x4*)(bsl + 8 * i + 4 * hh), c2_ = *(const LAS f32x4*)(c2l + 8 * i + 4 * hh); \
+        _Pragma("unroll") for (int ks = 0; ks < 16; ++ks) { const bf16x8 wv_ = *(const LAS bf16x8*)(wl + (((GATE) * 4 + (ks >> 2)) * 32 + l31) * 72 + 16 * (ks & 3) + 8 * hh); \
+            const bf16x8 xb_ = *(const LAS bf16x8*)(xs_ + (t_ + (ks >> 2)) * 72 + 16 * (ks & 3) + 8 * hh); \
+            acc_ = __builtin_amdgcn_mfma_f32_32x32x16_bf16(wv_, xb_, acc_, 0, 0, 0); } \
+        const LAS float* bsl_ = cwl + 128 + (GATE) * 32; const LAS float* c2l_ = cwl + 192 + (GATE) * 32; \
+        if ((GATE) == 0) { \
+            _Pragma("unroll") for (int i = 0; i < 4; ++i) { f32x4 o_; const f32x4 bs_ = *(const LAS f32x4*)(bsl_ + 8 * i + 4 * hh), c2_ = *(const LAS f32x4*)(c2l_ + 8 * i + 4 * hh); \
                 _Pragma("unroll") for (int j = 0; j < 4; ++j) o_[j] = __builtin_amdgcn_exp2f(-c2_[j] * fsigmoid(acc_[4 * i + j] + bs_[j])); \
-                *(LAS f32x4*)(dst_ + t_ * 36 + 8 * i + 4 * hh) = o_; } \
+                *(LAS f32x4*)((dst) + t_ * 36 + 8 * i + 4 * hh) = o_; } \
         } else { \
-            _Pragma("unroll") for (int i = 0; i < 4; ++i) { f32x4 xc_ = *(const LAS f32x4*)(c2l + 8 * i + 4 * hh); const f32x4 bs_ = *(const LAS f32x4*)(bsl + 8 * i + 4 * hh); \
-                _Pragma("unroll") for (int k = 0; k < 4; ++k) { const u32x2 w_ = *(const LAS u32x2*)(xrl + (t_ + k) * 72 + jo + 8 * i + 4 * hh); const f32x4 cw_ = *(const LAS f32x4*)(cwl + k * 32 + 8 * i + 4 * hh); \
+            _Pragma("unroll") for (int i = 0; i < 4; ++i) { f32x4 xc_ = *(const LAS f32x4*)(c2l_ + 8 * i + 4 * hh); const f32x4 bs_ = *(const LAS f32x4*)(bsl_ + 8 * i + 4 * hh); \
+                _Pragma("unroll") for (int k = 0; k < 4; ++k) { const u32x2 w_ = *(const LAS u32x2*)(xs_ + (t_ + k) * 72 + jo + 8 * i + 4 * hh); const f32x4 cw_ = *(const LAS f32x4*)(cwl + k * 32 + 8 * i + 4 * hh); \
                     xc_[0] += cw_[0] * bf_lo(w_.x); xc_[1] += cw_[1] * bf_hi(w_.x); xc_[2] += cw_[2] * bf_lo(w_.y); xc_[3] += cw_[3] * bf_hi(w_.y); } \
                 f32x4 o_; \
                 _Pragma("unroll") for (int j = 0; j < 4; ++j) o_[j] = fsigmoid(acc_[4 * i + j] + bs_[j]) * xc_[j]; \
-                *(LAS f32x4*)(dst_ + t_ * 36 + 8 * i + 4 * hh) = o_; } \
+                *(LAS f32x4*)((dst) + t_ * 36 + 8 * i + 4 * hh) = o_; } \
         } } while (0)
-    MB_LOAD_RAW(0); MB_LOAD_GY(0);
-    MB_STORE_RAW();
+    if (!is_c) { MB_LOAD_RAW(0); hq = (u32x4){0u, 0u, 0u, 0u}; MB_STORE_RAW(0); MB_LOAD_RAW(1); MB_STORE_RAW(1); MB_LOAD_RAW(2); MB_LOAD_GY(0); }
     LDS_BARRIER();
-    MB_LOAD_RAW(1);
-    MB_COMPUTE(0);
+    if (is_c) { MB_GATE(0, 0, alb); MB_GATE(1, 0, gil); }
     LDS_BARRIER();
+    float a16[16], g16[16];
     for (int tile = 0; tile < NT; ++tile) {
-        if (tile + 1 < NT) MB_STORE_RAW();
-        *(LAS u32x4*)(gyl + (tid >> 2) * 32 + (tid & 3) * 8) = gq;
-        if (tile > 0) *(u32x4*)(obase + (size_t)(tile - 1) * 128 * DM) = *(const LAS u32x4*)(ol + (tid >> 2) * 32 + (tid & 3) * 8);
-        const LAS float* al = axb + (tile & 1) * 9216; const LAS float* gi = al + 4608;
-        float a8[8], g8[8]; float A = 1.f, Hh = 0.f;
-#pragma unroll
-        for (int s = 0; s < 8; ++s) { const float av = al[(8 * seg + s) * 36 + sc]; a8[s] = av; g8[s] = __builtin_amdgcn_sqrtf(fmaxf(1.0f - av * av, 0.f)) * gi[(8 * seg + s) * 36 + sc]; A *= av; Hh = av * Hh + g8[s]; }
-        sA[seg * 32 + sc] = A; sH[seg * 32 + sc] = Hh;
+        if (is_c) { if (tile + 1 < NT) MB_GATE(0, (tile + 1) & 1, alb + ((tile + 1) & 1) * 4608); }
+        else {
+            const LAS float* al = alb + (tile & 1) * 4608; float A = 1.f, Hh = 0.f;
+#pragma unroll
+            for (int s = 0; s < 16; ++s) { const float av = al[(16 * seg + s) * 36 + sc]; a16[s] = av; g16[s] = __builtin_amdgcn_sqrtf(fmaxf(1.0f - av * av, 0.f)) * gil[(16 * seg + s) * 36 + sc]; A *= av; Hh = av * Hh + g16[s]; }
+            sA[seg * 32 + sc] = A; sH[seg * 32 + sc] = Hh;
+            MB_STORE_RAW(tile & 1);
+            MB_LOAD_RAW(tile + 3 < NT ? tile + 3 : NT - 1);
+        }
         LDS_BARRIER();
-        if (tile + 2 < NT) MB_LOAD_RAW(tile + 2);
-        if (tile + 1 < NT) { MB_LOAD_GY(tile + 1); MB_COMPUTE((tile + 1) & 1); }
-        float h = cry[(tile & 1) * 32 + sc];
-#pragma unroll
-        for (int s = 0; s < 15; ++s) { const float As = sA[s * 32 + sc], Hs = sH[s * 32 + sc]; h = (s < seg) ? As * h + Hs : h; }
-#pragma unroll
-        for (int s = 0; s < 8; ++s) { h = a8[s] * h + g8[s]; ol[(8 * seg + s) * 32 + sc] = f2bf(h * bf1(gyl[(8 * seg + s) * 32 + sc])); }
-        if (seg == 15) cry[((tile + 1) & 1) * 32 + sc] = h;
+        if (is_c) { if (tile + 1 < NT) MB_GATE(1, (tile + 1) & 1, gil); }
+        else {
+            float h = cry[(tile & 1) * 32 + sc];
+#pragma unroll
+            for (int s = 0; s < 7; ++s) { const float As = sA[s * 32 + sc], Hs = sH[s * 32 + sc]; h = (s < seg) ? As * h + Hs : h; }
+            bf16_t* op = obase + (size_t)tile * 128 * DM;
+#pragma unroll
+            for (int s = 0; s < 16; ++s) { h = a16[s] * h + g16[s]; op[(size_t)s * DM] = f2bf(h * __builtin_bit_cast(float, gy[s] << 16)); }
+            if (seg == 7) cry[((tile + 1) & 1) * 32 + sc] = h;
+            MB_LOAD_GY(tile + 1 < NT ? tile + 1 : NT - 1);
+        }
         LDS_BARRIER();
     }
-    *(u32x4*)(obase + (size_t)(NT - 1) * 128 * DM) = *(const LAS u32x4*)(ol + (tid >> 2) * 32 + (tid & 3) * 8);
 #undef MB_LOAD_RAW
 #undef MB_STORE_RAW
 #undef MB_LOAD_GY
-#undef MB_COMPUTE
+#undef MB_GATE
 }
 
 __device__ __forceinline__ void grid_barrier(unsigned* bar) {
@@ -616,14 +596,14 @@
     if (IN(3)) { PH for (int u = bx; u < M / 128; u += G) mixerA_unit(lds, u, Z, (bf16_t*)ka->out, (const bf16_t*)(ws + WS_WSB), ka->in[5], ka->in[6], ka->in[8]); }
     SEAM(3);
     if (IN(4)) { PH
-        { SO S; S.init(M, DM, G, bx); pg8::Gemm g{(const bf16_t*)ka->out, (const bf16_t*)(ws + WS_WA), M, DM, DM, DM}; EpiGate<false> E{Z + 1024, Z + 4096, ZLD}; pg8::gemm_phase<EpiGate<false>, SO, true, true>(lds, g, S, E); }
+        { SO S; S.init(M, DM, G, bx); pg8::Gemm g{(const bf16_t*)ka->out, (const bf16_t*)(ws + WS_WA), M, DM, DM, DM}; EpiGate<false> E{Z + ZSEC, Z + 4 * ZSEC, ZLD}; pg8::gemm_phase<EpiGate<false>, SO, true, true>(lds, g, S, E); }
         __syncthreads();
-        { SO S; S.init(M, DM, G, bx); pg8::Gemm g{(const bf16_t*)ka->out + (size_t)M * DM, (const bf16_t*)(ws + WS_WB), M, DM, DM, DM}; EpiGate<true> E{Z + 1024, Z + 5120, ZLD}; pg8::gemm_phase<EpiGate<true>, SO, true, true>(lds, g, S, E); }
+        { SO S; S.init(M, DM, G, bx); pg8::Gemm g{(const bf16_t*)ka->out + (size_t)M * DM, (const bf16_t*)(ws + WS_WB), M, DM, DM, DM}; EpiGate<true> E{Z + ZSEC, Z + 5 * ZSEC, ZLD}; pg8::gemm_phase<EpiGate<true>, SO, true, true>(lds, g, S, E); }
         __syncthreads();
     }
     SEAM(4);
-    if (IN(5)) { PH PO S; S.init(DM, bx); pg8::Gemm g{Z + 1024, (const bf16_t*)(ws + WS_WO), M, DM, DM, ZLD}; EpiPlain E{Z + 2048, ZLD}; pg8::gemm_phase<EpiPlain, PO, true, true>(lds, g, S, E); __syncthreads(); }
-    if (IN(6)) { PH WV norm_pass<false, true>((const unsigned char*)(ka->in[0] + (size_t)bx * 256 * DM), (size_t)DM * 4, Z + (size_t)bx * 256 * ZLD + 2048, ZLD, ka->in[3], (unsigned char*)ka->out + ((size_t)bx << 20), (size_t)DM * 2, ka->in[19], H + (size_t)bx * 256 * DM, wave, lane); }
+    if (IN(5)) { PH PO S; S.init(DM, bx); pg8::Gemm g{Z + ZSEC, (const bf16_t*)(ws + WS_WO), M, DM, DM, ZLD}; EpiPlain E{Z + 2 * ZSEC, ZLD}; pg8::gemm_phase<EpiPlain, PO, true, true>(lds, g, S, E); __syncthreads(); }
+    if (IN(6)) { PH WV norm_pass<false, true>((const unsigned char*)(ka->in[0] + (size_t)bx * 256 * DM), (size_t)DM * 4, Z + 2 * ZSEC + (size_t)bx * 256 * ZLD, ZLD, ka->in[3], (unsigned char*)ka->out + ((size_t)bx << 20), (size_t)DM * 2, ka->in[19], H + (size_t)bx * 256 * DM, wave, lane); }
     SEAM(6);
     if (IN(7)) { PH pg8::Gemm g{H, (const bf16_t*)(ws + WS_WGU), M, NGU, DM, DM}; SO S; S.init(M, NGU, G, bx); EpiSwiglu E{(bf16_t*)(ws + WS_ACT)};
         pg8::gemm_phase<EpiSwiglu, SO, true, true>(lds, g, S, E); }
```

Result: faster. 3.186 ms (-2.8%).
